# Kernel optimization log

Measured on AMD Instinct MI355X. Metric: run time of the kernel, lower is better.

## Reference

```python
import math
import jax
import jax.numpy as jnp
from jax import lax

D_MODEL = 1024
BATCH = 16
SEQ = 4096
DEPTH = 1

GRID_W = 64
CTX_LEN = 256
NORM_EPS = 1e-6

POOL_WINDOWS = (2, 4, 8, 16)
N_POOL_GROUPS = 4
POOL_WIDTH = D_MODEL
POOL_GROUP = POOL_WIDTH // N_POOL_GROUPS

SSD_EXPAND = 2
D_INNER = SSD_EXPAND * D_MODEL
HEAD_DIM = 64
N_HEADS = D_INNER // HEAD_DIM
D_STATE = 128
N_BC_GROUPS = 4
CONV_K = 4
CONV_LEFT = CONV_K // 2
CHUNK = 128
N_DIR = 2
SSD_NORM_GROUPS = N_BC_GROUPS
CONV_DIM = D_INNER + 2 * N_BC_GROUPS * D_STATE

N_BRANCH = 2
OFF_POOL_V = 0
OFF_POOL_Z = OFF_POOL_V + POOL_WIDTH
OFF_SSD_Z = OFF_POOL_Z + POOL_WIDTH
OFF_GATE = OFF_SSD_Z + D_INNER
OFF_XBC = OFF_GATE + N_BRANCH * D_MODEL
OFF_DT = OFF_XBC + CONV_DIM
IN_COLS = OFF_DT + N_DIR * N_HEADS


def rmsnorm(x, w):
    xf = x.astype(jnp.float32)
    y = xf * lax.rsqrt(jnp.mean(xf * xf, axis=-1, keepdims=True) + NORM_EPS)
    return (y * w.astype(jnp.float32)).astype(x.dtype)


def adaln(cond, w_ada, b_ada):
    mod = jax.nn.silu(cond) @ w_ada + b_ada
    return jnp.split(mod, 3, axis=-1)


def centred_dwconv(u, w, b):
    l = u.shape[1]
    up = jnp.pad(u, ((0, 0), (CONV_LEFT, CONV_K - 1 - CONV_LEFT), (0, 0)))
    out = up[:, 0:l] * w[0]
    for k in range(1, CONV_K):
        out = out + up[:, k:k + l] * w[k]
    return out + b


def box_mean(v, k, axis):
    n = v.shape[axis]
    lo, hi = k // 2, k - 1 - k // 2
    cs = jnp.cumsum(v.astype(jnp.float32), axis=axis)
    pad = [(0, 0)] * v.ndim
    pad[axis] = (1, 0)
    cs = jnp.pad(cs, pad)
    t = jnp.arange(n)
    i_hi = jnp.minimum(t + hi + 1, n)
    i_lo = jnp.maximum(t - lo, 0)
    s = jnp.take(cs, i_hi, axis=axis) - jnp.take(cs, i_lo, axis=axis)
    shape = [1] * v.ndim
    shape[axis] = n
    cnt = (i_hi - i_lo).astype(jnp.float32).reshape(shape)
    return (s / cnt).astype(v.dtype)


def pool_mixer(v, pool_w, pool_scale, rows):
    b, l, _ = v.shape
    diffs = []
    for gi, k in enumerate(POOL_WINDOWS):
        vg = v[..., gi * POOL_GROUP:(gi + 1) * POOL_GROUP]
        if rows is None:
            m = box_mean(vg, k, 1)
        else:
            vg2 = vg.reshape(b, rows, GRID_W, POOL_GROUP)
            m = box_mean(box_mean(vg2, k, 1), k, 2).reshape(b, l, POOL_GROUP)
        diffs.append(m - vg)
    d = jnp.stack(diffs, axis=2)
    y = jnp.einsum('blgi,gio->blgo', d, pool_w).reshape(b, l, POOL_WIDTH)
    return y * pool_scale


def ssd_prep(xbc_raw, dt_raw, conv_w, conv_b, dt_bias, a_log):
    b, l, _ = xbc_raw.shape
    xbc = jax.nn.silu(centred_dwconv(xbc_raw, conv_w, conv_b))
    bc = N_BC_GROUPS * D_STATE
    xs = xbc[..., :D_INNER].reshape(b, l, N_HEADS, HEAD_DIM)
    Bm = xbc[..., D_INNER:D_INNER + bc].reshape(b, l, N_BC_GROUPS, D_STATE)
    Cm = xbc[..., D_INNER + bc:].reshape(b, l, N_BC_GROUPS, D_STATE)
    dt = jax.nn.softplus((dt_raw.reshape(b, l, N_DIR, N_HEADS) + dt_bias).astype(jnp.float32))
    A = -jnp.exp(a_log.astype(jnp.float32))
    return xs, Bm, Cm, dt, A


def ssd_scan(xs, dt, A, Bm, Cm, h0, with_output):
    b, l, h, p = xs.shape
    g, n = Bm.shape[2], Bm.shape[3]
    r = h // g
    nc = l // CHUNK
    a_cs = jnp.cumsum((dt * A).reshape(b, nc, CHUNK, g, r), axis=2)
    xdt = (xs * dt[..., None].astype(xs.dtype)).reshape(b, nc, CHUNK, g, r, p)
    Br = Bm.reshape(b, nc, CHUNK, g, n)
    a_last = a_cs[:, :, -1]
    to_end = jnp.exp(a_last[:, :, None] - a_cs).astype(xs.dtype)
    states = jnp.einsum('bcjgn,bcjgrp->bcgrpn', Br, xdt * to_end[..., None])
    chunk_decay = jnp.exp(a_last).astype(xs.dtype)
    if h0 is None:
        h0 = jnp.zeros((b, h, p, n), xs.dtype)

    def step(carry, inp):
        s, d = inp
        nxt = d[..., None, None] * carry + s
        return nxt, (carry if with_output else None)

    h_final, h_start = lax.scan(step, h0.reshape(b, g, r, p, n),
                                (jnp.moveaxis(states, 1, 0), jnp.moveaxis(chunk_decay, 1, 0)))
    h_final = h_final.reshape(b, h, p, n)
    if not with_output:
        return None, h_final
    h_start = jnp.moveaxis(h_start, 0, 1)
    Cr = Cm.reshape(b, nc, CHUNK, g, n)
    seg = a_cs[:, :, :, None] - a_cs[:, :, None]
    lower = jnp.tril(jnp.ones((CHUNK, CHUNK), dtype=bool))[:, :, None, None]
    L = jnp.exp(jnp.where(lower, seg, -jnp.inf)).astype(xs.dtype)
    cb = jnp.einsum('bcign,bcjgn->bcijg', Cr, Br)
    y_diag = jnp.einsum('bcijgr,bcjgrp->bcigrp', cb[..., None] * L, xdt)
    y_off = jnp.einsum('bcign,bcgrpn->bcigrp', Cr, h_start) * jnp.exp(a_cs).astype(xs.dtype)[..., None]
    return (y_diag + y_off).reshape(b, l, h, p), h_final


def bidir_ssd(xs, dt, A, Bm, Cm, h0_f, h0_b, with_output):
    fl = lambda t: jnp.flip(t, axis=1)
    y_f, st_f = ssd_scan(xs, dt[:, :, 0], A[0], Bm, Cm, h0_f, with_output)
    y_b, st_b = ssd_scan(fl(xs), fl(dt[:, :, 1]), A[1], fl(Bm), fl(Cm), h0_b, with_output)
    y = (y_f + fl(y_b)) if with_output else None
    return y, st_f, st_b


def gated_group_rmsnorm(y, z, w):
    b, l, d = y.shape
    u = (y * jax.nn.silu(z)).astype(jnp.float32).reshape(b, l, SSD_NORM_GROUPS, d // SSD_NORM_GROUPS)
    u = u * lax.rsqrt(jnp.mean(u * u, axis=-1, keepdims=True) + NORM_EPS)
    return (u.reshape(b, l, d) * w.astype(jnp.float32)).astype(y.dtype)


def mixer(h, w_in, b_merge, pool_w, pool_scale, conv_w, conv_b, dt_bias, a_log, d_skip, ssd_norm,
          w_proj_pool, w_proj_ssd, w_out, h0_f, h0_b, rows):
    b, l, _ = h.shape
    proj = h @ w_in
    v = proj[..., OFF_POOL_V:OFF_POOL_Z]
    z_pool = proj[..., OFF_POOL_Z:OFF_SSD_Z]
    z_ssd = proj[..., OFF_SSD_Z:OFF_GATE]
    gates = jax.nn.sigmoid(proj[..., OFF_GATE:OFF_XBC] + b_merge)
    xbc_raw = proj[..., OFF_XBC:OFF_DT]
    dt_raw = proj[..., OFF_DT:]
    y_pool = pool_mixer(v, pool_w, pool_scale, rows) * jax.nn.silu(z_pool)
    xs, Bm, Cm, dt, A = ssd_prep(xbc_raw, dt_raw, conv_w, conv_b, dt_bias, a_log)
    y_ssd, st_f, st_b = bidir_ssd(xs, dt, A, Bm, Cm, h0_f, h0_b, True)
    y_ssd = (y_ssd + d_skip[:, None] * xs).reshape(b, l, D_INNER)
    y_ssd = gated_group_rmsnorm(y_ssd, z_ssd, ssd_norm)
    merged = gates[..., :D_MODEL] * (y_pool @ w_proj_pool) + gates[..., D_MODEL:] * (y_ssd @ w_proj_ssd)
    return merged @ w_out, st_f, st_b


def context_states(hc, w_in, conv_w, conv_b, dt_bias, a_log):
    proj = hc @ w_in[:, OFF_XBC:]
    xs, Bm, Cm, dt, A = ssd_prep(proj[..., :CONV_DIM], proj[..., CONV_DIM:], conv_w, conv_b, dt_bias, a_log)
    _, st_f, st_b = bidir_ssd(xs, dt, A, Bm, Cm, None, None, False)
    return st_f, st_b


def _normal(key, shape, scale):
    return jax.random.normal(key, shape, jnp.float32) * scale


def setup_inputs(seed: int = 0) -> dict:
    key = jax.random.key(seed)
    ks = jax.random.split(key, 24)
    D = D_MODEL
    dt0 = jnp.exp(jax.random.uniform(ks[12], (DEPTH, N_DIR, N_HEADS), jnp.float32,
                                     minval=math.log(1e-3), maxval=math.log(1e-1)))
    return {
        'x': _normal(ks[0], (BATCH, SEQ, D), 1.0),
        'c': _normal(ks[1], (BATCH, D), 1.0),
        'ctx': _normal(ks[2], (BATCH, CTX_LEN, D), 1.0),
        'c_ctx': _normal(ks[3], (D,), 1.0),
        'w_ada': _normal(ks[4], (DEPTH, D, 3 * D), 0.5 * D ** -0.5),
        'b_ada': _normal(ks[5], (DEPTH, 3 * D), 0.02),
        'norm_pre': 1.0 + _normal(ks[6], (DEPTH, D), 0.05),
        'norm_post': 1.0 + _normal(ks[7], (DEPTH, D), 0.05),
        'w_in': _normal(ks[8], (DEPTH, D, IN_COLS), D ** -0.5),
        'b_merge': _normal(ks[9], (DEPTH, N_BRANCH * D), 0.02),
        'pool_w': _normal(ks[10], (DEPTH, N_POOL_GROUPS, POOL_GROUP, POOL_GROUP), POOL_GROUP ** -0.5),
        'pool_scale': 1.0 + _normal(ks[11], (DEPTH, POOL_WIDTH), 0.05),
        'conv_w': _normal(ks[13], (DEPTH, CONV_K, CONV_DIM), CONV_K ** -0.5),
        'conv_b': _normal(ks[14], (DEPTH, CONV_DIM), 0.02),
        'dt_bias': dt0 + jnp.log(-jnp.expm1(-dt0)),
        'a_log': jnp.log(jax.random.uniform(ks[15], (DEPTH, N_DIR, N_HEADS), jnp.float32, minval=1.0, maxval=16.0)),
        'd_skip': 1.0 + _normal(ks[16], (DEPTH, N_HEADS), 0.05),
        'ssd_norm': 1.0 + _normal(ks[17], (DEPTH, D_INNER), 0.05),
        'w_proj_pool': _normal(ks[18], (DEPTH, POOL_WIDTH, D), POOL_WIDTH ** -0.5),
        'w_proj_ssd': _normal(ks[19], (DEPTH, D_INNER, D), D_INNER ** -0.5),
        'w_out': _normal(ks[20], (DEPTH, D, D), D ** -0.5),
    }


def reference(x, c, ctx, c_ctx, w_ada, b_ada, norm_pre, norm_post, w_in, b_merge, pool_w, pool_scale,
              conv_w, conv_b, dt_bias, a_log, d_skip, ssd_norm, w_proj_pool, w_proj_ssd, w_out):
    rows = x.shape[1] // GRID_W
    for layer in range(DEPTH):
        shift, scale, gate = adaln(c[:, None, :], w_ada[layer], b_ada[layer])
        shift_c, scale_c, gate_c = adaln(c_ctx, w_ada[layer], b_ada[layer])
        hc = rmsnorm(ctx, norm_pre[layer]) * (1.0 + scale_c) + shift_c
        if layer + 1 < DEPTH:
            out_c, st_f, st_b = mixer(hc, w_in[layer], b_merge[layer], pool_w[layer], pool_scale[layer],
                                      conv_w[layer], conv_b[layer], dt_bias[layer], a_log[layer],
                                      d_skip[layer], ssd_norm[layer], w_proj_pool[layer],
                                      w_proj_ssd[layer], w_out[layer], None, None, None)
            ctx_next = ctx + gate_c * rmsnorm(out_c, norm_post[layer])
        else:
            st_f, st_b = context_states(hc, w_in[layer], conv_w[layer], conv_b[layer],
                                        dt_bias[layer], a_log[layer])
            ctx_next = ctx
        hx = rmsnorm(x, norm_pre[layer]) * (1.0 + scale) + shift
        out_x, _, _ = mixer(hx, w_in[layer], b_merge[layer], pool_w[layer], pool_scale[layer],
                            conv_w[layer], conv_b[layer], dt_bias[layer], a_log[layer],
                            d_skip[layer], ssd_norm[layer], w_proj_pool[layer],
                            w_proj_ssd[layer], w_out[layer], st_f, st_b, rows)
        x = x + gate * rmsnorm(out_x, norm_post[layer])
        ctx = ctx_next
    return x
```

## Files before the change

### kernel.hip

```cpp
#include <hip/hip_runtime.h>
#include <hip/hip_cooperative_groups.h>
#include <cstdio>
#include <cstdint>
namespace cg = cooperative_groups;
namespace pg8 {
#define PG8_LAS __attribute__((address_space(3)))
typedef unsigned short bf16_t;
typedef short bf16x8 __attribute__((ext_vector_type(8)));
typedef float f32x4 __attribute__((ext_vector_type(4)));
typedef unsigned u32x4 __attribute__((ext_vector_type(4)));
constexpr int BM = 256, BK = 64, HALF = 128, HTB = HALF * BK * 2  , STAGE_BYTES = 8 * HTB, NXCD = 8, WGM = 8;

__host__ __device__ __forceinline__ int lds_byte(int r, int c) { const int st = (r >> 4) * 2 + (c >> 5), rr = r & 15, cc = c & 31, ob = rr * 64 + cc * 2; return st * 1024 + (ob ^ (((ob >> 9) & 1) << 5)); }
__host__ __device__ __forceinline__ void stage_rc(int b, int& R, int& C) { const int st = b / 1024, sb = b % 1024, swz = sb ^ (((sb >> 9) & 1) << 5); R = (st >> 1) * 16 + swz / 64; C = (st & 1) * 32 + (swz % 64) / 2; }
__host__ __device__ __forceinline__ int perm32(int rho) { const int n = rho >> 4, i = rho & 15; return 8 * (i >> 2) + 4 * n + (i & 3); }

struct Unit { int pm, pn; };
struct Gemm { const bf16_t* A; const bf16_t* Bt; int lda, ldb, K, a_pn_off; };
struct StaticOrder {
    int nM, nN, nwg, G, c;
    __host__ __device__ void init(int M, int N, int G_, int c_) { nM = M / BM; nN = N / BM; nwg = nM * nN; G = G_; c = c_; }
    __host__ __device__ bool next(int i, Unit& u) const {
        const long L = (long)i * G + c; if (L >= nwg) return false;
        int wgid = (int)L; { const int q = nwg / NXCD, r = nwg % NXCD, xcd = wgid % NXCD, off = wgid / NXCD; wgid = (xcd < r ? xcd * (q + 1) : r * (q + 1) + (xcd - r) * q) + off; }
        const int nig = WGM * nN, gid = wgid / nig, fm = gid * WGM, gsz = (nM - fm) < WGM ? (nM - fm) : WGM;
        u.pm = fm + ((wgid % nig) % gsz); u.pn = (wgid % nig) / gsz; return true;
    }
    __device__ __forceinline__ void a_ready(const Unit&) const {}
    __device__ __forceinline__ void done(const Unit&) const {}
};
typedef float f32x2_cv __attribute__((ext_vector_type(2)));
typedef __bf16 bf16x2_cv __attribute__((ext_vector_type(2)));
__device__ __forceinline__ unsigned cvt_pk_bf16(float lo, float hi) { const f32x2_cv v = {lo, hi}; const bf16x2_cv b = __builtin_convertvector(v, bf16x2_cv); return __builtin_bit_cast(unsigned, b); }
template <class Epi, class Sched, bool ALIGN_EPI = false, bool SP2 = false>
__device__ __forceinline__ void gemm_phase(PG8_LAS unsigned char* lds, const Gemm g, const Sched& S, const Epi& E, int tid_in) {
    int tid_l = tid_in; asm volatile("" : "+v"(tid_l));
    const int tid = tid_l, wid = __builtin_amdgcn_readfirstlane(tid >> 6), lane = tid & 63, wr = wid >> 2, wc = wid & 3, fr = lane & 15, fq = lane >> 4;
    const int K = g.K, nt = K / BK;
    unsigned voffA[2], voffB[2];
#pragma unroll
    for (int i = 0; i < 2; ++i) { int R, C; stage_rc(tid * 16 + i * 8192, R, C); const int Rb = Epi::PERM ? ((R & ~31) + perm32(R & 31)) : R;
        voffA[i] = (unsigned)(R * g.lda + C) * 2u; voffB[i] = (unsigned)(Rb * g.ldb + C) * 2u; }
    const size_t kstep = (size_t)(BK * 2);
    const size_t hstepA = (size_t)HALF * g.lda * 2, hstepB = (size_t)HALF * g.ldb * 2;
    const size_t tstepA = 2 * hstepA, tstepB = 2 * hstepB, pnoffA = (size_t)g.a_pn_off * 2;
    const unsigned ldsw = (unsigned)wid * 1024u;
    const int aoff = lds_byte(wr * 64 + fr, fq * 8), boff = lds_byte(wc * 32 + fr, fq * 8);
#define PG8_SA(b, h) (((b) * 2 + (h)) * HTB)
#define PG8_SB(b, h) ((4 + (b) * 2 + (h)) * HTB)
#define PG8_STAGE(bufoff, gbase, voff) do { _Pragma("unroll") for (int _i = 0; _i < 2; ++_i) \
        __builtin_amdgcn_global_load_lds((const unsigned*)((const char*)(gbase) + (voff)[_i]), (PG8_LAS unsigned*)(lds + (bufoff) + ldsw + _i * 8192), 16, 0, 0); } while (0)
#define PG8_LDA(dst, b, h) do { _Pragma("unroll") for (int m = 0; m < 4; ++m) _Pragma("unroll") for (int k = 0; k < 2; ++k) dst[m][k] = *(const PG8_LAS bf16x8*)(lds + PG8_SA(b, h) + aoff + m * 2048 + k * 1024); } while (0)
#define PG8_LDB(dst, b, h) do { _Pragma("unroll") for (int n = 0; n < 2; ++n) _Pragma("unroll") for (int k = 0; k < 2; ++k) dst[n][k] = *(const PG8_LAS bf16x8*)(lds + PG8_SB(b, h) + boff + n * 2048 + k * 1024); } while (0)
#define PG8_MMA(ai, bj, At, Bt) do { __builtin_amdgcn_s_setprio(1); _Pragma("unroll") for (int m = 0; m < 4; ++m) _Pragma("unroll") for (int n = 0; n < 2; ++n) _Pragma("unroll") for (int k = 0; k < 2; ++k) \
        acc[ai][bj][m][n] = __builtin_amdgcn_mfma_f32_16x16x32_bf16(Bt[n][k], At[m][k], acc[ai][bj][m][n], 0, 0, 0); __builtin_amdgcn_s_setprio(0); } while (0)
#define PG8_WAIT_V(n) asm volatile("s_waitcnt vmcnt(" #n ")" ::: "memory")
#define PG8_WAIT_L(n) asm volatile("s_waitcnt lgkmcnt(" #n ")" ::: "memory")
#define PG8_BAR __builtin_amdgcn_s_barrier()
#define PG8_SCHED __builtin_amdgcn_sched_barrier(0)
    Unit cur, nxt; int ui = 0;
    if (!S.next(0, cur)) return;
    f32x4 acc[2][2][4][2];
#pragma unroll
    for (int a = 0; a < 2; ++a)
#pragma unroll
        for (int b = 0; b < 2; ++b)
#pragma unroll
            for (int m = 0; m < 4; ++m)
#pragma unroll
                for (int n = 0; n < 2; ++n) acc[a][b][m][n] = (f32x4){0.f, 0.f, 0.f, 0.f};
    bf16x8 At[4][2], B0[2][2], B1[2][2];
    const char* cA = (const char*)g.A + (size_t)cur.pm * tstepA + (size_t)cur.pn * pnoffA; const char* cB = (const char*)g.Bt + (size_t)cur.pn * tstepB;
    S.a_ready(cur);
    if constexpr (SP2) {
        PG8_STAGE(PG8_SB(0, 0), cB, voffB); PG8_STAGE(PG8_SB(0, 1), cB + hstepB, voffB); PG8_STAGE(PG8_SA(0, 0), cA, voffA); PG8_STAGE(PG8_SA(0, 1), cA + hstepA, voffA);
        if (wr == 1) PG8_BAR;
        PG8_WAIT_V(2); PG8_BAR;
        PG8_STAGE(PG8_SB(1, 0), cB + kstep, voffB); PG8_STAGE(PG8_SA(1, 0), cA + kstep, voffA); PG8_STAGE(PG8_SB(1, 1), cB + hstepB + kstep, voffB);
        PG8_WAIT_V(6); PG8_BAR;
    } else {
        PG8_STAGE(PG8_SB(0, 0), cB, voffB); PG8_STAGE(PG8_SA(0, 0), cA, voffA); PG8_STAGE(PG8_SB(0, 1), cB + hstepB, voffB); PG8_STAGE(PG8_SA(0, 1), cA + hstepA, voffA);
        if (wr == 1) PG8_BAR;
        PG8_WAIT_V(4); PG8_BAR;
        PG8_STAGE(PG8_SB(1, 0), cB + kstep, voffB); PG8_STAGE(PG8_SA(1, 0), cA + kstep, voffA); PG8_STAGE(PG8_SB(1, 1), cB + hstepB + kstep, voffB);
        PG8_WAIT_V(6); PG8_BAR;
    }
    for (;;) {
        const bool has_next = S.next(ui + 1, nxt);
        const char* nA = has_next ? (const char*)g.A + (size_t)nxt.pm * tstepA + (size_t)nxt.pn * pnoffA : cA; const char* nB = has_next ? (const char*)g.Bt + (size_t)nxt.pn * tstepB : cB;
        for (int t = 0; t < nt; t += 2) {
            const bool last = (t == nt - 2);
            const char* a1 = cA + (size_t)(t + 1) * kstep;
            const char* a2 = last ? nA : cA + (size_t)(t + 2) * kstep; const char* b2 = last ? nB : cB + (size_t)(t + 2) * kstep;
            const char* a3 = a2 + kstep; const char* b3 = b2 + kstep;
            if (last && has_next) S.a_ready(nxt);
            if constexpr (SP2) {
            PG8_LDB(B0, 0, 0); PG8_LDB(B1, 0, 1); PG8_SCHED; PG8_LDA(At, 0, 0); PG8_STAGE(PG8_SA(1, 1), a1 + hstepA, voffA);
            PG8_WAIT_V(8); PG8_WAIT_L(0); PG8_BAR; PG8_MMA(0, 0, At, B0); PG8_MMA(0, 1, At, B1); PG8_BAR; PG8_SCHED;
            PG8_LDA(At, 0, 1); PG8_STAGE(PG8_SB(0, 0), b2, voffB); PG8_STAGE(PG8_SB(0, 1), b2 + hstepB, voffB); PG8_STAGE(PG8_SA(0, 0), a2, voffA);
            PG8_WAIT_V(8); PG8_WAIT_L(0); PG8_BAR; PG8_MMA(1, 0, At, B0); PG8_MMA(1, 1, At, B1); PG8_BAR; PG8_SCHED;
            PG8_LDB(B0, 1, 0); PG8_LDB(B1, 1, 1); PG8_SCHED; PG8_LDA(At, 1, 0); PG8_STAGE(PG8_SA(0, 1), a2 + hstepA, voffA);
            PG8_WAIT_V(8); PG8_WAIT_L(0); PG8_BAR; PG8_MMA(0, 0, At, B0); PG8_MMA(0, 1, At, B1); PG8_BAR; PG8_SCHED;
            PG8_LDA(At, 1, 1); PG8_STAGE(PG8_SB(1, 0), b3, voffB); PG8_STAGE(PG8_SB(1, 1), b3 + hstepB, voffB); PG8_STAGE(PG8_SA(1, 0), a3, voffA);
            PG8_WAIT_V(8); PG8_WAIT_L(0); PG8_BAR; PG8_MMA(1, 0, At, B0); PG8_MMA(1, 1, At, B1); PG8_BAR; PG8_SCHED;
            } else {
            PG8_LDB(B0, 0, 0); PG8_SCHED; PG8_LDA(At, 0, 0); PG8_STAGE(PG8_SA(1, 1), a1 + hstepA, voffA);
            PG8_WAIT_L(8); PG8_BAR; PG8_WAIT_L(0); PG8_MMA(0, 0, At, B0); PG8_BAR; PG8_SCHED;
            PG8_LDB(B1, 0, 1); PG8_STAGE(PG8_SB(0, 0), b2, voffB);
            PG8_BAR; PG8_WAIT_L(0); PG8_MMA(0, 1, At, B1); PG8_BAR;
            PG8_LDA(At, 0, 1); PG8_STAGE(PG8_SA(0, 0), a2, voffA);
            PG8_BAR; PG8_WAIT_L(0); PG8_MMA(1, 0, At, B0); PG8_BAR; PG8_SCHED;
            PG8_STAGE(PG8_SB(0, 1), b2 + hstepB, voffB);
            PG8_WAIT_V(6); PG8_BAR; PG8_MMA(1, 1, At, B1); PG8_BAR;
            PG8_LDB(B0, 1, 0); PG8_SCHED; PG8_LDA(At, 1, 0); PG8_STAGE(PG8_SA(0, 1), a2 + hstepA, voffA);
            PG8_WAIT_L(8); PG8_BAR; PG8_WAIT_L(0); PG8_MMA(0, 0, At, B0); PG8_BAR; PG8_SCHED;
            PG8_LDB(B1, 1, 1); PG8_STAGE(PG8_SB(1, 0), b3, voffB);
            PG8_BAR; PG8_WAIT_L(0); PG8_MMA(0, 1, At, B1); PG8_BAR;
            PG8_LDA(At, 1, 1); PG8_STAGE(PG8_SA(1, 0), a3, voffA);
            PG8_BAR; PG8_WAIT_L(0); PG8_MMA(1, 0, At, B0); PG8_BAR; PG8_SCHED;
            PG8_STAGE(PG8_SB(1, 1), b3 + hstepB, voffB);
            PG8_WAIT_V(6); PG8_BAR; PG8_MMA(1, 1, At, B1); PG8_BAR;
            }
        }
        if constexpr (ALIGN_EPI) { if (wr == 0) PG8_BAR; }
        if constexpr (!Epi::AFTER_DRAIN) { E(acc, cur, wr, wc, fr, fq); S.done(cur); }
        if (!has_next) break;
#pragma unroll
        for (int a = 0; a < 2; ++a)
#pragma unroll
            for (int b = 0; b < 2; ++b)
#pragma unroll
                for (int m = 0; m < 4; ++m)
#pragma unroll
                    for (int n = 0; n < 2; ++n) acc[a][b][m][n] = (f32x4){0.f, 0.f, 0.f, 0.f};
        cur = nxt; cA = nA; cB = nB; ++ui;
        if constexpr (ALIGN_EPI) { if (wr == 1) PG8_BAR; }
    }
    PG8_WAIT_V(0);
    if constexpr (!ALIGN_EPI) { if (wr == 0) PG8_BAR; }
    PG8_BAR;
    if constexpr (Epi::AFTER_DRAIN) { E.fused(acc, cur, wr, wc, fr, fq, lds, wid, lane); S.done(cur); }
#undef PG8_SA
#undef PG8_SB
#undef PG8_STAGE
#undef PG8_LDA
#undef PG8_LDB
#undef PG8_MMA
#undef PG8_WAIT_V
#undef PG8_WAIT_L
#undef PG8_BAR
#undef PG8_SCHED
}
}
using pg8::bf16_t; using pg8::bf16x8; using pg8::f32x4; using pg8::u32x4; using pg8::cvt_pk_bf16;
#define LAS __attribute__((address_space(3)))
#define GAS __attribute__((address_space(1)))
typedef unsigned u32x2 __attribute__((ext_vector_type(2)));
#define DI __device__ __forceinline__

constexpr int D = 1024, BATCH = 16, SEQ = 4096, CTXL = 256, NH = 32;
constexpr int INP = 9472;
constexpr int NB = 8, T = NB * SEQ, NGRP = BATCH / NB, CT = BATCH * CTXL;
constexpr float EPS = 1e-6f;
constexpr int NTHR = 512;
constexpr int LDS_BYTES = 147456;

constexpr size_t MiB = 1u << 20;
constexpr size_t al256(size_t x) { return (x + 255) & ~(size_t)255; }
constexpr size_t WS_WIN = 0;
constexpr size_t WS_WPP = WS_WIN + al256((size_t)INP * 1024 * 2);
constexpr size_t WS_WPS = WS_WPP + 2 * MiB;
constexpr size_t WS_WO = WS_WPS + 4 * MiB;
constexpr size_t WS_PW = WS_WO + 2 * MiB;
constexpr size_t WS_MOD = WS_PW + MiB / 2;
constexpr size_t WS_HC = WS_MOD + al256(17 * 3072 * 4);
constexpr size_t WS_CXBC = WS_HC + (size_t)CT * 1024 * 2;
constexpr size_t WS_CDT = WS_CXBC + (size_t)CT * 3072 * 2;
constexpr size_t WS_CXT = WS_CDT + (size_t)CT * 64 * 4;
constexpr size_t WS_CBT = WS_CXT + (size_t)CT * 2048 * 2;
constexpr size_t WS_CDTV = WS_CBT + (size_t)CT * 512 * 2;
constexpr size_t WS_CACS = WS_CDTV + (size_t)2 * CT * 32 * 4;
constexpr size_t WS_HX = WS_CACS + (size_t)2 * CT * 32 * 4;
constexpr size_t WS_V = WS_HX + (size_t)T * 1024 * 2;
constexpr size_t WS_SZS = WS_V + (size_t)T * 1024 * 2;
constexpr size_t WS_GATES = WS_SZS + (size_t)T * 2048 * 2;
constexpr size_t WS_XBC = WS_GATES + (size_t)T * 2048 * 2;
constexpr size_t WS_DTR = WS_XBC + (size_t)T * 3072 * 2;
constexpr size_t WS_XT = WS_DTR + (size_t)T * 64 * 4;
constexpr size_t WS_CG = WS_XT + (size_t)T * 2048 * 2;
constexpr size_t WS_BT = WS_CG + (size_t)T * 512 * 2;
constexpr size_t WS_GT = WS_BT + (size_t)T * 512 * 2;
constexpr size_t WS_DTV = WS_GT + (size_t)T * 512 * 2;
constexpr size_t WS_ACS = WS_DTV + (size_t)2 * T * 32 * 4;
constexpr size_t WS_END = WS_ACS + (size_t)2 * T * 32 * 4;
constexpr size_t WS_BAR = al256(WS_END);
constexpr size_t WS_YF = WS_XBC, WS_YP = WS_XBC + (size_t)T * 2048 * 2, WS_YB = WS_HX, WS_MRG = WS_HX;
static_assert(WS_BAR + 16384 <= 1024 * MiB, "workspace map");

DI float bflo(unsigned w) { return __uint_as_float(w << 16); }
DI float bfhi(unsigned w) { return __uint_as_float(w & 0xffff0000u); }
DI float silu_f(float x) { return x * __builtin_amdgcn_rcpf(1.f + __expf(-x)); }
DI float sigm_f(float x) { return __builtin_amdgcn_rcpf(1.f + __expf(-x)); }
DI float wave_sum(float v, int lane) {
#pragma unroll
    for (int o = 1; o < 64; o <<= 1) v += __int_as_float(__builtin_amdgcn_ds_bpermute((lane ^ o) << 2, __float_as_int(v)));
    return v;
}
DI u32x4 pack8(const float* o) { u32x4 w; w.x = cvt_pk_bf16(o[0], o[1]); w.y = cvt_pk_bf16(o[2], o[3]); w.z = cvt_pk_bf16(o[4], o[5]); w.w = cvt_pk_bf16(o[6], o[7]); return w; }
DI void unpack8(u32x4 w, float* o) { o[0] = bflo(w.x); o[1] = bfhi(w.x); o[2] = bflo(w.y); o[3] = bfhi(w.y); o[4] = bflo(w.z); o[5] = bfhi(w.z); o[6] = bflo(w.w); o[7] = bfhi(w.w); }
#define MFMA16(a, b, c) __builtin_amdgcn_mfma_f32_16x16x32_bf16((a), (b), (c), 0, 0, 0)

DI int fresh_lane() { unsigned m = ~0u; asm volatile("" : "+s"(m)); int l = (int)__builtin_amdgcn_mbcnt_hi(m, __builtin_amdgcn_mbcnt_lo(m, 0u)); asm volatile("" : "+v"(l)); return l; }
struct EpiInProj {
    static constexpr bool PERM = true, AFTER_DRAIN = false;
    bf16_t *V, *SZP, *SZS, *GATES, *XBC; float* DT; const float* b_merge; int pn_base;
    __device__ __forceinline__ void operator()(const f32x4 (&acc)[2][2][4][2], const pg8::Unit& u, int wr, int wc, int, int) const { const int ln_ = fresh_lane(), fr = ln_ & 15, fq = ln_ >> 4;
        const int pn = u.pn + pn_base; int mode, ldc, colt; bf16_t* O;
        if (pn < 4) { mode = 0; O = V; ldc = 1024; colt = pn * 256; }
        else if (pn < 8) { mode = 1; O = SZP; ldc = 1024; colt = (pn - 4) * 256; }
        else if (pn < 16) { mode = 1; O = SZS; ldc = 2048; colt = (pn - 8) * 256; }
        else if (pn < 24) { mode = 2; O = GATES; ldc = 2048; colt = (pn - 16) * 256; }
        else if (pn < 36) { mode = 0; O = XBC; ldc = 3072; colt = (pn - 24) * 256; }
        else { mode = 3; O = nullptr; ldc = 64; colt = 0; }
        const int row0 = u.pm * 256 + wr * 64 + fr;
        if (mode == 3) {
            if (wc < 2) {
#pragma unroll
                for (int ai = 0; ai < 2; ++ai)
#pragma unroll
                    for (int m = 0; m < 4; ++m) { float* rp = DT + (size_t)(row0 + ai * 128 + m * 16) * 64 + wc * 32 + 8 * fq;
                        *(GAS f32x4*)rp = acc[ai][0][m][0]; *(GAS f32x4*)(rp + 4) = acc[ai][0][m][1]; }
            }
            return;
        }
        const int col0 = colt + wc * 32 + 8 * fq;
#define INPROJ_WALK(...) \
        _Pragma("unroll") for (int ai = 0; ai < 2; ++ai) _Pragma("unroll") for (int m = 0; m < 4; ++m) { bf16_t* rowp = O + (size_t)(row0 + ai * 128 + m * 16) * ldc + col0; \
            _Pragma("unroll") for (int bj = 0; bj < 2; ++bj) { f32x4 v0 = acc[ai][bj][m][0], v1 = acc[ai][bj][m][1]; __VA_ARGS__ \
                u32x4 w; w.x = cvt_pk_bf16(v0[0], v0[1]); w.y = cvt_pk_bf16(v0[2], v0[3]); w.z = cvt_pk_bf16(v1[0], v1[1]); w.w = cvt_pk_bf16(v1[2], v1[3]); \
                *(GAS u32x4*)(rowp + bj * 128) = w; } asm volatile("" ::: "memory"); }
        if (mode == 0) { INPROJ_WALK() }
        else if (mode == 1) { INPROJ_WALK(_Pragma("unroll") for (int e = 0; e < 4; ++e) { v0[e] = silu_f(v0[e]); v1[e] = silu_f(v1[e]); }) }
        else { f32x4 bm[2][2];
            _Pragma("unroll") for (int bj = 0; bj < 2; ++bj) { bm[bj][0] = *(const GAS f32x4*)(b_merge + col0 + bj * 128); bm[bj][1] = *(const GAS f32x4*)(b_merge + col0 + bj * 128 + 4); }
            INPROJ_WALK({ _Pragma("unroll") for (int e = 0; e < 4; ++e) { v0[e] = sigm_f(v0[e] + bm[bj][0][e]); v1[e] = sigm_f(v1[e] + bm[bj][1][e]); } }) }
#undef INPROJ_WALK
    }
};
#define EPI_WALK(...) \
    const int row0_ = u.pm * 256 + wr * 64 + fr, col0_ = u.pn * 256 + wc * 32 + 8 * fq; \
    _Pragma("unroll") for (int ai = 0; ai < 2; ++ai) _Pragma("unroll") for (int m = 0; m < 4; ++m) { const size_t row = (size_t)(row0_ + ai * 128 + m * 16); \
    _Pragma("unroll") for (int bj = 0; bj < 2; ++bj) { const int col = col0_ + bj * 128; const f32x4 v0 = acc[ai][bj][m][0], v1 = acc[ai][bj][m][1]; __VA_ARGS__ } asm volatile("" ::: "memory"); }

#define EPI_ROW(g_) ((size_t)(row0_ + ((g_) >> 2) * 128 + ((g_) & 3) * 16))
struct EpiPool {
    static constexpr bool PERM = true, AFTER_DRAIN = false;
    bf16_t* YP; const bf16_t* SZP; const float* pscale;
    __device__ __forceinline__ void operator()(const f32x4 (&acc)[2][2][4][2], const pg8::Unit& u, int wr, int wc, int, int) const { const int ln_ = fresh_lane(), fr = ln_ & 15, fq = ln_ >> 4;
        const int row0_ = u.pm * 256 + wr * 64 + fr, col0_ = u.pn * 256 + wc * 32 + 8 * fq;
        f32x4 ps[2][2];
#pragma unroll
        for (int bj = 0; bj < 2; ++bj) { ps[bj][0] = *(const GAS f32x4*)(pscale + col0_ + bj * 128); ps[bj][1] = *(const GAS f32x4*)(pscale + col0_ + bj * 128 + 4); }
        u32x4 cur[2], nxt[2];
#pragma unroll
        for (int bj = 0; bj < 2; ++bj) { cur[bj] = *(const GAS u32x4*)(SZP + EPI_ROW(0) * 1024 + col0_ + bj * 128); nxt[bj] = cur[bj]; }
#pragma unroll
        for (int g = 0; g < 8; ++g) { const int ai = g >> 2, m = g & 3;
            if (g < 7) {
#pragma unroll
                for (int bj = 0; bj < 2; ++bj) nxt[bj] = *(const GAS u32x4*)(SZP + EPI_ROW(g + 1) * 1024 + col0_ + bj * 128); }
            asm volatile("" ::: "memory");
#pragma unroll
            for (int bj = 0; bj < 2; ++bj) { const f32x4 v0 = acc[ai][bj][m][0], v1 = acc[ai][bj][m][1]; float z[8]; unpack8(cur[bj], z); float o[8];
#pragma unroll
                for (int e = 0; e < 4; ++e) { o[e] = v0[e] * ps[bj][0][e] * z[e]; o[4 + e] = v1[e] * ps[bj][1][e] * z[4 + e]; }
                *(GAS u32x4*)(YP + EPI_ROW(g) * 1024 + col0_ + bj * 128) = pack8(o); }
#pragma unroll
            for (int bj = 0; bj < 2; ++bj) cur[bj] = nxt[bj]; }
    }
};
struct EpiM1 {
    static constexpr bool PERM = true, AFTER_DRAIN = false;
    float* TMP; const bf16_t* GATES;
    __device__ __forceinline__ void operator()(const f32x4 (&acc)[2][2][4][2], const pg8::Unit& u, int wr, int wc, int, int) const { const int ln_ = fresh_lane(), fr = ln_ & 15, fq = ln_ >> 4;
        const int row0_ = u.pm * 256 + wr * 64 + fr, col0_ = u.pn * 256 + wc * 32 + 8 * fq;
        u32x4 cur[2], nxt[2];
#pragma unroll
        for (int bj = 0; bj < 2; ++bj) { cur[bj] = *(const GAS u32x4*)(GATES + EPI_ROW(0) * 2048 + col0_ + bj * 128); nxt[bj] = cur[bj]; }
#pragma unroll
        for (int g = 0; g < 8; ++g) { const int ai = g >> 2, m = g & 3;
            if (g < 7) {
#pragma unroll
                for (int bj = 0; bj < 2; ++bj) nxt[bj] = *(const GAS u32x4*)(GATES + EPI_ROW(g + 1) * 2048 + col0_ + bj * 128); }
            asm volatile("" ::: "memory");
#pragma unroll
            for (int bj = 0; bj < 2; ++bj) { const f32x4 v0 = acc[ai][bj][m][0], v1 = acc[ai][bj][m][1]; float gt[8]; unpack8(cur[bj], gt); f32x4 o0, o1;
#pragma unroll
                for (int e = 0; e < 4; ++e) { o0[e] = v0[e] * gt[e]; o1[e] = v1[e] * gt[4 + e]; }
                float* tp = TMP + EPI_ROW(g) * 1024 + col0_ + bj * 128; *(GAS f32x4*)tp = o0; *(GAS f32x4*)(tp + 4) = o1; }
#pragma unroll
            for (int bj = 0; bj < 2; ++bj) cur[bj] = nxt[bj]; }
    }
};
struct EpiM2 {
    static constexpr bool PERM = true, AFTER_DRAIN = false;
    const float* TMP; const bf16_t* GATES; bf16_t* MRG;
    __device__ __forceinline__ void operator()(const f32x4 (&acc)[2][2][4][2], const pg8::Unit& u, int wr, int wc, int, int) const { const int ln_ = fresh_lane(), fr = ln_ & 15, fq = ln_ >> 4;
        const int row0_ = u.pm * 256 + wr * 64 + fr, col0_ = u.pn * 256 + wc * 32 + 8 * fq;
        u32x4 cg_[2], ng_[2]; f32x4 ct_[2][2], nt_[2][2];
#pragma unroll
        for (int bj = 0; bj < 2; ++bj) { cg_[bj] = *(const GAS u32x4*)(GATES + EPI_ROW(0) * 2048 + 1024 + col0_ + bj * 128); const float* tp = TMP + EPI_ROW(0) * 1024 + col0_ + bj * 128; ct_[bj][0] = *(const GAS f32x4*)tp; ct_[bj][1] = *(const GAS f32x4*)(tp + 4);
            ng_[bj] = cg_[bj]; nt_[bj][0] = ct_[bj][0]; nt_[bj][1] = ct_[bj][1]; }
#pragma unroll
        for (int g = 0; g < 8; ++g) { const int ai = g >> 2, m = g & 3;
            if (g < 7) {
#pragma unroll
                for (int bj = 0; bj < 2; ++bj) { ng_[bj] = *(const GAS u32x4*)(GATES + EPI_ROW(g + 1) * 2048 + 1024 + col0_ + bj * 128); const float* tp = TMP + EPI_ROW(g + 1) * 1024 + col0_ + bj * 128; nt_[bj][0] = *(const GAS f32x4*)tp; nt_[bj][1] = *(const GAS f32x4*)(tp + 4); } }
            asm volatile("" ::: "memory");
#pragma unroll
            for (int bj = 0; bj < 2; ++bj) { const f32x4 v0 = acc[ai][bj][m][0], v1 = acc[ai][bj][m][1]; float gt[8]; unpack8(cg_[bj], gt); float o[8];
#pragma unroll
                for (int e = 0; e < 4; ++e) { o[e] = ct_[bj][0][e] + v0[e] * gt[e]; o[4 + e] = ct_[bj][1][e] + v1[e] * gt[4 + e]; }
                *(GAS u32x4*)(MRG + EPI_ROW(g) * 1024 + col0_ + bj * 128) = pack8(o); }
#pragma unroll
            for (int bj = 0; bj < 2; ++bj) { cg_[bj] = ng_[bj]; ct_[bj][0] = nt_[bj][0]; ct_[bj][1] = nt_[bj][1]; } }
    }
};
struct EpiF32 {
    static constexpr bool PERM = true, AFTER_DRAIN = false;
    float* O;
    __device__ __forceinline__ void operator()(const f32x4 (&acc)[2][2][4][2], const pg8::Unit& u, int wr, int wc, int, int) const { const int ln_ = fresh_lane(), fr = ln_ & 15, fq = ln_ >> 4;
        EPI_WALK({ *(GAS f32x4*)(O + row * 1024 + col) = v0; *(GAS f32x4*)(O + row * 1024 + col + 4) = v1; })
    }
};
DI void transpose_item(const float* W, int K, int N, bf16_t* WT, int ldo, int row_off, LAS float* scr, int item, int lane) {
    const int nblk = N / 32, kb = item / nblk, nb = item % nblk, k0 = 64 * kb, n0 = 32 * nb;
#pragma unroll 8
    for (int i = 0; i < 32; ++i) { const int kk = 2 * i + (lane >> 5); scr[kk * 33 + (lane & 31)] = ((const GAS float*)W)[(size_t)(k0 + kk) * N + n0 + (lane & 31)]; }
    asm volatile("s_waitcnt lgkmcnt(0)" ::: "memory");
    const int c = lane & 7;
#pragma unroll
    for (int j = 0; j < 4; ++j) { const int n = (lane >> 3) + 8 * j; const LAS float* s = scr + (8 * c) * 33 + n;
        u32x4 o; o.x = cvt_pk_bf16(s[0 * 33], s[1 * 33]); o.y = cvt_pk_bf16(s[2 * 33], s[3 * 33]); o.z = cvt_pk_bf16(s[4 * 33], s[5 * 33]); o.w = cvt_pk_bf16(s[6 * 33], s[7 * 33]);
        *(GAS u32x4*)(WT + (size_t)(row_off + n0 + n) * ldo + k0 + 8 * c) = o; }
    asm volatile("s_waitcnt lgkmcnt(0)" ::: "memory");
}
DI void mod_item(LAS unsigned char* lds, const float* c, const float* c_ctx, const float* w_ada, const float* b_ada, float* MOD, int item, int tid) {
    LAS float* sS = (LAS float*)lds;
    LAS float* sP = (LAS float*)(lds + 17 * 1024 * 4);
    for (int i = tid; i < 17 * 1024; i += NTHR) { const float v = i < 16 * 1024 ? ((const GAS float*)c)[i] : ((const GAS float*)c_ctx)[i - 16 * 1024]; sS[i] = silu_f(v); }
    __syncthreads();
    const int col = tid & 63, kseg = tid >> 6, n = item * 64 + col;
    float acc[17];
#pragma unroll
    for (int r = 0; r < 17; ++r) acc[r] = 0.f;
    for (int k = kseg * 128; k < kseg * 128 + 128; ++k) { const float w = ((const GAS float*)w_ada)[(size_t)k * 3072 + n];
#pragma unroll
        for (int r = 0; r < 17; ++r) acc[r] += sS[r * 1024 + k] * w; }
#pragma unroll
    for (int r = 0; r < 17; ++r) sP[(kseg * 17 + r) * 64 + col] = acc[r];
    __syncthreads();
    for (int i = tid; i < 17 * 64; i += NTHR) { const int r = i >> 6, cc = i & 63; float s = ((const GAS float*)b_ada)[item * 64 + cc];
#pragma unroll
        for (int q = 0; q < 8; ++q) s += sP[(q * 17 + r) * 64 + cc];
        ((GAS float*)MOD)[r * 3072 + item * 64 + cc] = s; }
    __syncthreads();
}
DI void modnorm_row(const float* xrow, const float* npre, const float* mod, bf16_t* orow, int lane) {
    f32x4 v[4]; float ss = 0.f;
#pragma unroll
    for (int j = 0; j < 4; ++j) { v[j] = *(const GAS f32x4*)(xrow + 4 * lane + 256 * j); ss += (v[j].x * v[j].x + v[j].y * v[j].y) + (v[j].z * v[j].z + v[j].w * v[j].w); }
    const float rstd = rsqrtf(wave_sum(ss, lane) * (1.f / 1024.f) + EPS);
#pragma unroll
    for (int j = 0; j < 4; ++j) { const int c0 = 4 * lane + 256 * j; const f32x4 w = *(const GAS f32x4*)(npre + c0), sh = *(const GAS f32x4*)(mod + c0), sc = *(const GAS f32x4*)(mod + 1024 + c0);
        f32x4 o;
#pragma unroll
        for (int e = 0; e < 4; ++e) o[e] = v[j][e] * rstd * w[e] * (1.f + sc[e]) + sh[e];
        u32x2 p; p.x = cvt_pk_bf16(o[0], o[1]); p.y = cvt_pk_bf16(o[2], o[3]); *(GAS u32x2*)(orow + c0) = p; }
}
DI void final_row(float* yrow, const float* xrow, const float* npost, const float* gate, int lane) {
    f32x4 v[4]; float ss = 0.f;
#pragma unroll
    for (int j = 0; j < 4; ++j) { v[j] = *(const GAS f32x4*)(yrow + 4 * lane + 256 * j); ss += (v[j].x * v[j].x + v[j].y * v[j].y) + (v[j].z * v[j].z + v[j].w * v[j].w); }
    const float rstd = rsqrtf(wave_sum(ss, lane) * (1.f / 1024.f) + EPS);
#pragma unroll
    for (int j = 0; j < 4; ++j) { const int c0 = 4 * lane + 256 * j; const f32x4 w = *(const GAS f32x4*)(npost + c0), g = *(const GAS f32x4*)(gate + c0), x = *(const GAS f32x4*)(xrow + c0);
        f32x4 o;
#pragma unroll
        for (int e = 0; e < 4; ++e) o[e] = x[e] + g[e] * (v[j][e] * rstd * w[e]);
        *(GAS f32x4*)(yrow + c0) = o; }
}
DI void gnorm_item(bf16_t* yf, const bf16_t* yb, const bf16_t* szs, const float* w, int lane) {
    float a[8], b[8], z[8], u[8]; unpack8(*(const GAS u32x4*)(yf + lane * 8), a); unpack8(*(const GAS u32x4*)(yb + lane * 8), b); unpack8(*(const GAS u32x4*)(szs + lane * 8), z);
    float ss = 0.f;
#pragma unroll
    for (int e = 0; e < 8; ++e) { u[e] = (a[e] + b[e]) * z[e]; ss += u[e] * u[e]; }
    const float r = rsqrtf(wave_sum(ss, lane) * (1.f / 512.f) + EPS);
    const f32x4 w0 = *(const GAS f32x4*)(w + lane * 8), w1 = *(const GAS f32x4*)(w + lane * 8 + 4);
    float o[8];
#pragma unroll
    for (int e = 0; e < 4; ++e) { o[e] = u[e] * r * w0[e]; o[4 + e] = u[4 + e] * r * w1[e]; }
    *(GAS u32x4*)(yf + lane * 8) = pack8(o);
}

constexpr int RS = 272;
DI void conv_xs_wave(LAS unsigned char* wl, const bf16_t* src, int L, int c, int hb, bf16_t* dst_tile, const float* conv_w, const float* conv_b, int lane) {
    const int cp = lane & 31, th = lane >> 5, ch = hb * 64 + 2 * cp;
    float w0[4], w1[4];
#pragma unroll
    for (int k = 0; k < 4; ++k) { w0[k] = ((const GAS float*)conv_w)[k * 3072 + ch]; w1[k] = ((const GAS float*)conv_w)[k * 3072 + ch + 1]; }
    const float b0 = ((const GAS float*)conv_b)[ch], b1 = ((const GAS float*)conv_b)[ch + 1];
    const int t0 = c * 128 + th * 64 - 2;
    unsigned raw[67];
#pragma unroll
    for (int r = 0; r < 67; ++r) { const int t = t0 + r; raw[r] = 0u; if (t >= 0 && t < L) raw[r] = *(const GAS unsigned*)(src + (size_t)t * 3072 + ch); }
#pragma unroll
    for (int blk = 0; blk < 8; ++blk) { float o0[8], o1[8];
#pragma unroll
        for (int u = 0; u < 8; ++u) { float s0 = b0, s1 = b1;
#pragma unroll
            for (int k = 0; k < 4; ++k) { s0 += w0[k] * bflo(raw[blk * 8 + u + k]); s1 += w1[k] * bfhi(raw[blk * 8 + u + k]); }
            o0[u] = silu_f(s0); o1[u] = silu_f(s1); }
        *(LAS u32x4*)(wl + (2 * cp) * RS + (th * 64 + blk * 8) * 2) = pack8(o0);
        *(LAS u32x4*)(wl + (2 * cp + 1) * RS + (th * 64 + blk * 8) * 2) = pack8(o1); }
    asm volatile("s_waitcnt lgkmcnt(0)" ::: "memory");
#pragma unroll
    for (int q = 0; q < 16; ++q) { const int row = q * 4 + (lane >> 4), cb = (lane & 15) * 16;
        *(GAS u32x4*)((char*)dst_tile + row * 256 + cb) = *(const LAS u32x4*)(wl + row * RS + cb); }
    asm volatile("s_waitcnt lgkmcnt(0)" ::: "memory");
}
DI void conv_bc_item(LAS unsigned char* lds, const bf16_t* src, int L, int c, int g, bf16_t* bt_tile, bf16_t* cg_rows, bf16_t* gt_tile, const float* conv_w, const float* conv_b, int tid) {
    LAS unsigned char* sB = lds; LAS unsigned char* sC = lds + 128 * RS;
    {
        const int p_ = tid & 127, tq = tid >> 7, mat = p_ >> 6, n2 = 2 * (p_ & 63), ch = 2048 + mat * 512 + g * 128 + n2;
        LAS unsigned char* sM = mat ? sC : sB;
        float w0[4], w1[4];
#pragma unroll
        for (int k = 0; k < 4; ++k) { w0[k] = ((const GAS float*)conv_w)[k * 3072 + ch]; w1[k] = ((const GAS float*)conv_w)[k * 3072 + ch + 1]; }
        const float b0 = ((const GAS float*)conv_b)[ch], b1 = ((const GAS float*)conv_b)[ch + 1];
        unsigned raw[4][11];
#pragma unroll
        for (int ps = 0; ps < 4; ++ps)
#pragma unroll
            for (int r = 0; r < 11; ++r) { const int t = c * 128 + (ps * 4 + tq) * 8 - 2 + r; raw[ps][r] = 0u; if (t >= 0 && t < L) raw[ps][r] = *(const GAS unsigned*)(src + (size_t)t * 3072 + ch); }
#pragma unroll
        for (int ps = 0; ps < 4; ++ps) { const int tk0 = (ps * 4 + tq) * 8; float o0[8], o1[8];
#pragma unroll
            for (int u = 0; u < 8; ++u) { float s0 = b0, s1 = b1;
#pragma unroll
                for (int k = 0; k < 4; ++k) { s0 += w0[k] * bflo(raw[ps][u + k]); s1 += w1[k] * bfhi(raw[ps][u + k]); }
                o0[u] = silu_f(s0); o1[u] = silu_f(s1);
                *(LAS unsigned*)(sM + (tk0 + u) * RS + n2 * 2) = cvt_pk_bf16(o0[u], o1[u]); }
            if (mat == 0) { const int cb_ = ((tk0 >> 5) * 64 + ((tk0 >> 3) & 3) * 16) * 16;
                *(GAS u32x4*)((char*)bt_tile + ((n2 >> 4) * 4096 + cb_ + (n2 & 15) * 16)) = pack8(o0); *(GAS u32x4*)((char*)bt_tile + (((n2 + 1) >> 4) * 4096 + cb_ + ((n2 + 1) & 15) * 16)) = pack8(o1); } }
    }
    __syncthreads();
    if (cg_rows) {
#pragma unroll
        for (int q = 0; q < 4; ++q) { const int f = tid + 512 * q, rb = f >> 8, ks = (f >> 6) & 3, ln = f & 63;
            *(GAS u32x4*)((char*)cg_rows + f * 16) = *(const LAS u32x4*)(sC + (rb * 16 + (ln & 15)) * RS + (ks * 32 + (ln >> 4) * 8) * 2); } }
    if (gt_tile) { const int wid = tid >> 6, lane = tid & 63, fr = lane & 15, fq = lane >> 4;
        f32x4 acc[8];
#pragma unroll
        for (int jb = 0; jb < 8; ++jb) acc[jb] = (f32x4){0.f, 0.f, 0.f, 0.f};
#pragma unroll
        for (int ks = 0; ks < 4; ++ks) { const bf16x8 cf = *(const LAS bf16x8*)(sC + (16 * wid + fr) * RS + (ks * 32 + fq * 8) * 2);
#pragma unroll
            for (int jb = 0; jb < 8; ++jb) { const bf16x8 bfr = *(const LAS bf16x8*)(sB + (jb * 16 + fr) * RS + (ks * 32 + fq * 8) * 2); acc[jb] = MFMA16(bfr, cf, acc[jb]); } }
#pragma unroll
        for (int jb = 0; jb < 8; ++jb) { u32x2 p; p.x = cvt_pk_bf16(acc[jb][0], acc[jb][1]); p.y = cvt_pk_bf16(acc[jb][2], acc[jb][3]);
            *(GAS u32x2*)((char*)gt_tile + ((wid * 4 + (jb >> 1)) * 1024 + (((jb & 1) * 2 + (fq >> 1)) * 16 + fr) * 16 + (fq & 1) * 8)) = p; } }
    __syncthreads();
}
constexpr float LOG2E = 1.4426950408889634f;
DI void dt_item(LAS unsigned char* lds, const float* dtr, int L, int c, float* dtv, float* acs, size_t dir_stride, const float* dt_bias, const float* a_log, int tid) {
    LAS float* sTot = (LAS float*)lds;
    const int col = tid & 63, seg = tid >> 6, dir = col >> 5, h = col & 31;
    const float bias = ((const GAS float*)dt_bias)[col], A = -__expf(((const GAS float*)a_log)[col]);
    float dtl[16], cs[16];
#pragma unroll
    for (int u = 0; u < 16; ++u) { const float x = ((const GAS float*)dtr)[(size_t)(c * 128 + seg * 16 + u) * 64 + col] + bias; dtl[u] = x > 20.f ? x : log1pf(expf(x)); }
    float run = 0.f;
    if (dir == 0) {
#pragma unroll
        for (int u = 0; u < 16; ++u) { run += dtl[u] * A; cs[u] = run; }
    } else {
#pragma unroll
        for (int u = 15; u >= 0; --u) { run += dtl[u] * A; cs[u] = run; }
    }
    sTot[seg * 64 + col] = run;
    __syncthreads();
    float off = 0.f;
#pragma unroll
    for (int s = 0; s < 8; ++s) { const float v = sTot[s * 64 + col]; if (dir == 0 ? (s < seg) : (s > seg)) off += v; }
    const size_t o = (size_t)dir * dir_stride + (size_t)h * L + c * 128 + seg * 16;
#pragma unroll
    for (int q = 0; q < 4; ++q) { *(GAS f32x4*)(dtv + o + 4 * q) = (f32x4){dtl[4 * q], dtl[4 * q + 1], dtl[4 * q + 2], dtl[4 * q + 3]};
        *(GAS f32x4*)(acs + o + 4 * q) = (f32x4){(cs[4 * q] + off) * LOG2E, (cs[4 * q + 1] + off) * LOG2E, (cs[4 * q + 2] + off) * LOG2E, (cs[4 * q + 3] + off) * LOG2E}; }
    __syncthreads();
}
DI void pool_wave(LAS unsigned char* wl, const bf16_t* v, bf16_t* dd, int r, int gi, int cq, int lane) {
    LAS float* sV = (LAS float*)wl;
    const int k = 2 << gi, lo = k >> 1, hi = k - 1 - lo;
    const int c8 = lane & 7, wq = lane >> 3, ch = gi * 256 + cq * 64 + c8 * 8;
    const int r_lo = max(r - lo, 0), r_hi = min(r + hi + 1, 64);
    const float inv_r = 1.f / (float)(r_hi - r_lo);
    float acc[8][8]; u32x4 ctr[8];
#pragma unroll
    for (int q = 0; q < 8; ++q) { ctr[q] = (u32x4){0u, 0u, 0u, 0u};
#pragma unroll
        for (int e = 0; e < 8; ++e) acc[q][e] = 0.f; }
    for (int rr = r_lo; rr < r_hi; ++rr) { u32x4 x[8];
#pragma unroll
        for (int q = 0; q < 8; ++q) x[q] = *(const GAS u32x4*)(v + ((size_t)(rr * 64 + wq * 8 + q) * 1024 + ch));
#pragma unroll
        for (int q = 0; q < 8; ++q) { float f[8]; unpack8(x[q], f);
#pragma unroll
            for (int e = 0; e < 8; ++e) acc[q][e] += f[e];
            if (rr == r) ctr[q] = x[q]; } }
#pragma unroll
    for (int q = 0; q < 8; ++q) { LAS float* p = sV + (wq * 8 + q) * 68 + c8 * 8;
        *(LAS f32x4*)p = (f32x4){acc[q][0] * inv_r, acc[q][1] * inv_r, acc[q][2] * inv_r, acc[q][3] * inv_r};
        *(LAS f32x4*)(p + 4) = (f32x4){acc[q][4] * inv_r, acc[q][5] * inv_r, acc[q][6] * inv_r, acc[q][7] * inv_r}; }
    asm volatile("s_waitcnt lgkmcnt(0)" ::: "memory");
    const int wb = wq * 8;
    f32x4 s0 = (f32x4){0.f, 0.f, 0.f, 0.f}, s1 = s0;
    for (int ww = max(wb - lo, 0); ww < min(wb + hi + 1, 64); ++ww) { const LAS float* p = sV + ww * 68 + c8 * 8; s0 += *(const LAS f32x4*)p; s1 += *(const LAS f32x4*)(p + 4); }
#pragma unroll
    for (int q = 0; q < 8; ++q) { const int w = wb + q, w_lo = max(w - lo, 0), w_hi = min(w + hi + 1, 64);
        const float inv_w = 1.f / (float)(w_hi - w_lo); float cv[8]; unpack8(ctr[q], cv); float o[8];
#pragma unroll
        for (int e = 0; e < 4; ++e) { o[e] = s0[e] * inv_w - cv[e]; o[4 + e] = s1[e] * inv_w - cv[4 + e]; }
        *(GAS u32x4*)(dd + ((size_t)(r * 64 + w) * 1024 + ch)) = pack8(o);
        if (q < 7) { const int wa = w + 1 + hi, ws_ = w - lo;
            if (wa < 64) { const LAS float* p = sV + wa * 68 + c8 * 8; s0 += *(const LAS f32x4*)p; s1 += *(const LAS f32x4*)(p + 4); }
            if (ws_ >= 0) { const LAS float* p = sV + ws_ * 68 + c8 * 8; s0 -= *(const LAS f32x4*)p; s1 -= *(const LAS f32x4*)(p + 4); } } }
    asm volatile("s_waitcnt lgkmcnt(0)" ::: "memory");
}
#define LDS_BARRIER() do { asm volatile("s_waitcnt lgkmcnt(0)" ::: "memory"); __builtin_amdgcn_s_barrier(); asm volatile("" ::: "memory"); } while (0)
DI void ssd_phase(LAS unsigned char* lds, const unsigned char* ws, const float* d_skip_p, int b0, int vcu, int G, int tid_in) {
    int tid_l = tid_in; asm volatile("" : "+v"(tid_l));
    const int tid = tid_l, wid = __builtin_amdgcn_readfirstlane(tid >> 6), lane = tid & 63, fr = lane & 15, fq = lane >> 4;
    constexpr int TILE = 64 * RS, OFF_HB = 2 * TILE, OFF_SC = 4 * TILE;
    const unsigned lb = (unsigned)(size_t)lds;
    unsigned a_frag = lb + fr * RS + fq * 16, a_f = lb + OFF_SC + fq * 32, a_xw = lb + (tid >> 3) * RS + (tid & 7) * 32, a_hw = lb + OFF_HB + fr * RS + wid * 32 + fq * 8,
             a_ai = lb + OFF_SC + 512 + (wid * 16 + fr) * 4, a_sc = lb + OFF_SC;
    asm volatile("" : "+v"(a_frag), "+v"(a_f), "+v"(a_xw), "+v"(a_hw), "+v"(a_ai), "+v"(a_sc));
    unsigned ln_bt = wid * 4096 + lane * 16, ln_xt = tid * 32;
    asm volatile("" : "+v"(ln_bt), "+v"(ln_xt));
#define LN_DA() ({ unsigned t_ = ln_xt; asm volatile("" : "+v"(t_)); t_ >> 3; })
#define LN_Y() ({ unsigned t_ = ln_bt; asm volatile("" : "+v"(t_)); ((t_ >> 12) << 16) | (((t_ >> 4) & 15u) << 12) | (((t_ >> 8) & 3u) << 3); })
#define XTF(q, pb, ks) (*(const LAS bf16x8*)(a_frag + ((q) * TILE + (pb) * 16 * RS + (ks) * 64)))
#define HBF(q, pb, ks) (*(const LAS bf16x8*)(a_frag + (OFF_HB + (q) * TILE + (pb) * 16 * RS + (ks) * 64)))
#define SCV(q, arr, ks, half) (*(const LAS f32x4*)(a_f + ((q) * 2048 + (arr) * 512 + (ks) * 128 + (half) * 16)))
    for (int pair = vcu; pair < NB * 32; pair += G) {
        const int hh = pair & 7, g = (pair >> 3) & 3, bl = pair >> 5, h = g * 8 + hh, bg = b0 + bl;
        const float dsk = ((const GAS float*)d_skip_p)[h];
        f32x4 accH[2][4];
        u32x4 xt0[2], xt1[2]; bf16x8 bt[2][4], gt[2][4], cgf[2][4]; float r_dt[2], r_acs[2], r_alast[2], r_ref[2];
#pragma unroll
        for (int q = 0; q < 2; ++q) { xt0[q] = (u32x4){0u, 0u, 0u, 0u}; xt1[q] = xt0[q]; r_dt[q] = 0.f; r_acs[q] = 0.f; r_alast[q] = 0.f; r_ref[q] = 0.f;
#pragma unroll
            for (int k = 0; k < 4; ++k) { accH[q][k] = (f32x4){0.f, 0.f, 0.f, 0.f}; bt[q][k] = (bf16x8){0, 0, 0, 0, 0, 0, 0, 0}; gt[q][k] = bt[q][k]; cgf[q][k] = bt[q][k]; } }
#define UNI(v_) asm volatile("" : "+s"(v_))
#define SSD_LOAD_XT_DA(q, s_) do { const int s__ = (s_); unsigned xo, dof, aof; \
        if (s__ < 2) { const int cc = q == 0 ? s__ : 1 - s__; xo = (unsigned)WS_CXT + (unsigned)((bg * 2 + cc) * 2048 + h * 64) * 256u; const unsigned o = ((unsigned)((q * 16 + bg) * 32 + h) * 256u + cc * 128) * 4u; dof = (unsigned)WS_CDTV + o; aof = (unsigned)WS_CACS + o; } \
        else { const int c_ = q == 0 ? s__ - 2 : 33 - s__; xo = (unsigned)WS_XT + (unsigned)((bl * 32 + c_) * 2048 + h * 64) * 256u; const unsigned o = ((unsigned)((q * NB + bl) * 32 + h) * 4096u + c_ * 128) * 4u; dof = (unsigned)WS_DTV + o; aof = (unsigned)WS_ACS + o; } \
        UNI(xo); UNI(dof); UNI(aof); const unsigned char* xp = ws + xo; const unsigned char* dp = ws + dof; const unsigned char* ap = ws + aof; \
        xt0[q] = *(const GAS u32x4*)(xp + ln_xt); xt1[q] = *(const GAS u32x4*)(xp + ln_xt + 16); \
        if (tid < 128) { const unsigned ln_da = LN_DA(); r_dt[q] = *(const GAS float*)(dp + ln_da); r_acs[q] = *(const GAS float*)(ap + ln_da); r_ref[q] = *(const GAS float*)(ap + (q == 0 ? (ln_da | 124u) : (ln_da & ~124u))); } r_alast[q] = *(const GAS float*)(ap + (q == 0 ? 127 * 4 : 0)); } while (0)
#define SSD_LOAD_BT(q, s_) do { const int s__ = (s_); unsigned bo; \
        if (s__ < 2) { const int cc = q == 0 ? s__ : 1 - s__; bo = (unsigned)WS_CBT + (unsigned)((bg * 2 + cc) * 512 + g * 128) * 256u; } \
        else { const int c_ = q == 0 ? s__ - 2 : 33 - s__; bo = (unsigned)WS_BT + (unsigned)((bl * 32 + c_) * 512 + g * 128) * 256u; } \
        UNI(bo); const unsigned char* bp = ws + bo; \
        _Pragma("unroll") for (int ks = 0; ks < 4; ++ks) bt[q][ks] = *(const GAS bf16x8*)(bp + ln_bt + ks * 1024); } while (0)
#define SSD_LOAD_GT_CG(q, s_) do { const int c_ = q == 0 ? (s_) - 2 : 33 - (s_); \
        unsigned go = (unsigned)WS_GT + (unsigned)(((bl * 32 + c_) * 4 + g) * 128) * 256u, co = (unsigned)WS_CG + (unsigned)(((bl * 32 + c_) * 4 + g) * 128) * 256u; \
        UNI(go); UNI(co); const unsigned char* gp = ws + go; const unsigned char* cp_ = ws + co; \
        _Pragma("unroll") for (int ks = 0; ks < 4; ++ks) { gt[q][ks] = *(const GAS bf16x8*)(gp + ln_bt + ks * 1024); cgf[q][ks] = *(const GAS bf16x8*)(cp_ + ln_bt + ks * 1024); } } while (0)
        SSD_LOAD_XT_DA(0, 0); SSD_LOAD_XT_DA(1, 0); SSD_LOAD_BT(0, 0); SSD_LOAD_BT(1, 0);
        for (int s = 0; s < 34; ++s) {
            float alast[2];
#pragma unroll
            for (int q = 0; q < 2; ++q) {
                *(LAS u32x4*)(a_xw + q * TILE) = xt0[q]; *(LAS u32x4*)(a_xw + (q * TILE + 16)) = xt1[q];
#pragma unroll
                for (int pb = 0; pb < 4; ++pb) { u32x2 pk; pk.x = cvt_pk_bf16(accH[q][pb][0], accH[q][pb][1]); pk.y = cvt_pk_bf16(accH[q][pb][2], accH[q][pb][3]);
                    *(LAS u32x2*)(a_hw + (q * TILE + pb * 16 * RS)) = pk; }
                alast[q] = r_alast[q];
                if (tid < 128) { const unsigned a_sw = a_sc + LN_DA(); *(LAS float*)(a_sw + q * 2048) = r_dt[q]; *(LAS float*)(a_sw + (q * 2048 + 512)) = r_acs[q]; *(LAS float*)(a_sw + (q * 2048 + 1024)) = r_dt[q] * __builtin_amdgcn_exp2f(alast[q] - r_acs[q]);
                    *(LAS float*)(a_sw + (q * 2048 + 1536)) = r_dt[q] * __builtin_amdgcn_exp2f(r_ref[q] - r_acs[q]); }
            }
            LDS_BARRIER();
            if (s + 1 < 34) { SSD_LOAD_XT_DA(0, s + 1); SSD_LOAD_XT_DA(1, s + 1); }
            if (s >= 2) {
#pragma unroll
              for (int q = 0; q < 2; ++q) {
                const int c_ = q == 0 ? s - 2 : 33 - s;
                f32x4 accD[4];
#pragma unroll
                for (int pb = 0; pb < 4; ++pb) accD[pb] = (f32x4){0.f, 0.f, 0.f, 0.f};
                int i_l = wid * 16 + fr; asm volatile("" : "+v"(i_l)); const int i = i_l;
                const float acs_i = *(const LAS float*)(a_ai + q * 2048);
                const float ei = __builtin_amdgcn_exp2f(acs_i);
#pragma unroll
                for (int ks = 0; ks < 4; ++ks)
#pragma unroll
                    for (int pb = 0; pb < 4; ++pb) { const bf16x8 a = HBF(q, pb, ks); accD[pb] = MFMA16(a, cgf[q][ks], accD[pb]); }
#pragma unroll
                for (int pb = 0; pb < 4; ++pb) accD[pb] *= ei;
                const int ksd = wid >> 1;
#pragma unroll
                for (int ks = 0; ks < 4; ++ks) {
                    if (q == 0 ? (ks < ksd) : (ks > ksd)) {
                        const float R = *(const LAS float*)(a_sc + (q * 2048 + 512 + (q == 0 ? 32 * ks + 31 : 32 * ks) * 4));
                        const float rowf = __builtin_amdgcn_exp2f(acs_i - R);
                        const f32x4 c0 = SCV(q, 3, ks, 0), c1 = SCV(q, 3, ks, 1);
                        float gv[8]; unpack8(__builtin_bit_cast(u32x4, gt[q][ks]), gv); float mv[8];
#pragma unroll
                        for (int e = 0; e < 4; ++e) { mv[e] = gv[e] * (c0[e] * rowf); mv[4 + e] = gv[4 + e] * (c1[e] * rowf); }
                        const bf16x8 mf = __builtin_bit_cast(bf16x8, pack8(mv));
#pragma unroll
                        for (int pb = 0; pb < 4; ++pb) { const bf16x8 a = XTF(q, pb, ks); accD[pb] = MFMA16(a, mf, accD[pb]); }
                    } else if (ks == ksd) {
                        const int j0 = ks * 32 + fq * 8;
                        const f32x4 a0 = SCV(q, 1, ks, 0), a1 = SCV(q, 1, ks, 1), d0 = SCV(q, 0, ks, 0), d1 = SCV(q, 0, ks, 1);
                        float gv[8]; unpack8(__builtin_bit_cast(u32x4, gt[q][ks]), gv); float mv[8];
#pragma unroll
                        for (int e = 0; e < 8; ++e) { const int j = j0 + e; const float aj = e < 4 ? a0[e & 3] : a1[e & 3], dj = e < 4 ? d0[e & 3] : d1[e & 3];
                            const bool valid = q == 0 ? (j <= i) : (j >= i);
                            float val = gv[e] * __builtin_amdgcn_exp2f(acs_i - aj) * dj; if (q == 0 && j == i) val += dsk;
                            mv[e] = valid ? val : 0.f; }
                        const bf16x8 mf = __builtin_bit_cast(bf16x8, pack8(mv));
#pragma unroll
                        for (int pb = 0; pb < 4; ++pb) { const bf16x8 a = XTF(q, pb, ks); accD[pb] = MFMA16(a, mf, accD[pb]); }
                    }
                }
                unsigned yo = (unsigned)(q == 0 ? WS_YF : WS_YB) + ((unsigned)(bl * 4096 + c_ * 128) * 2048u + h * 64) * 2u; UNI(yo);
                unsigned char* yrow = (unsigned char*)ws + yo + LN_Y();
#pragma unroll
                for (int pb = 0; pb < 4; ++pb) { u32x2 pk; pk.x = cvt_pk_bf16(accD[pb][0], accD[pb][1]); pk.y = cvt_pk_bf16(accD[pb][2], accD[pb][3]);
                    *(GAS u32x2*)(yrow + pb * 32) = pk; }
                if (s + 1 < 34) SSD_LOAD_GT_CG(q, s + 1);
              }
            } else if (s + 1 >= 2) { SSD_LOAD_GT_CG(0, s + 1); SSD_LOAD_GT_CG(1, s + 1); }
#pragma unroll
            for (int q = 0; q < 2; ++q) {
                const float dec = __builtin_amdgcn_exp2f(alast[q]);
#pragma unroll
                for (int pb = 0; pb < 4; ++pb) accH[q][pb] *= dec;
#pragma unroll
                for (int ks = 0; ks < 4; ++ks) {
                    const f32x4 w0 = SCV(q, 2, ks, 0), w1 = SCV(q, 2, ks, 1);
                    float bv[8]; unpack8(__builtin_bit_cast(u32x4, bt[q][ks]), bv);
#pragma unroll
                    for (int e = 0; e < 4; ++e) { bv[e] *= w0[e]; bv[4 + e] *= w1[e]; }
                    const bf16x8 bw = __builtin_bit_cast(bf16x8, pack8(bv));
#pragma unroll
                    for (int pb = 0; pb < 4; ++pb) { const bf16x8 xf = XTF(q, pb, ks); accH[q][pb] = MFMA16(bw, xf, accH[q][pb]); } }
                if (s + 1 < 34) SSD_LOAD_BT(q, s + 1);
            }
            LDS_BARRIER();
        }
#undef SSD_LOAD_XT_DA
#undef SSD_LOAD_BT
#undef SSD_LOAD_GT_CG
#undef UNI
#undef LN_DA
#undef LN_Y
#undef XTF
#undef HBF
#undef SCV
    }
}

#define RLX_AGENT __ATOMIC_RELAXED, __HIP_MEMORY_SCOPE_AGENT
#define XB_TMO      128
#define XB_XCNT(j)  (256  + 64 * (j))
#define XB_XSUB(j)  (1280 + 64 * (j))
#define XB_XGEN(j)  (2304 + 64 * (j))
#define XB_TOP      3328
#define XB_TOPGEN   3392
#define XCD_BAR_WORDS 3456
#define XB_SPIN_CAP (1u << 18)

__device__ __forceinline__ unsigned xb_ld(unsigned* p)              { return __hip_atomic_load(p, __ATOMIC_RELAXED, __HIP_MEMORY_SCOPE_AGENT); }
__device__ __forceinline__ unsigned xb_add(unsigned* p, unsigned v) { return __hip_atomic_fetch_add(p, v, __ATOMIC_RELAXED, __HIP_MEMORY_SCOPE_AGENT); }
__device__ __forceinline__ unsigned xb_xcc_id() { return (unsigned)__builtin_amdgcn_s_getreg((3 << 11) | 20) & 0xFu; }
#define XB_SPIN(cond, bar) do { unsigned _sp = 0; while (cond) { __builtin_amdgcn_s_sleep(1); \
    if ((++_sp & 255u) == 0u) { if (xb_ld(&(bar)[XB_TMO])) break; if (_sp > XB_SPIN_CAP) { atomicAdd(&(bar)[XB_TMO], 1u); break; } } } } while (0)

struct XcdBarrier {
    unsigned* bar; unsigned x;
    volatile LAS unsigned* st;
};

__device__ __forceinline__ XcdBarrier xcd_barrier_post(unsigned* bar, volatile LAS unsigned* st) {
    XcdBarrier b; b.bar = bar; b.x = xb_xcc_id(); b.st = st;
    if (threadIdx.x == 0) (void)xb_add(&bar[XB_XCNT(b.x)], 1u);
    return b;
}
__device__ __forceinline__ void xcd_barrier_complete(unsigned* bar, unsigned x, unsigned& nloc, unsigned& nx) {
    const unsigned G = gridDim.x * gridDim.y * gridDim.z;
    unsigned sum, cnt, mine, sp = 0u;
    for (;;) {
        sum = 0u; cnt = 0u; mine = 0u;
#pragma unroll
        for (unsigned j = 0; j < 16; ++j) { const unsigned c = xb_ld(&bar[XB_XCNT(j)]); sum += c; cnt += (c > 0u) ? 1u : 0u; mine = (j == x) ? c : mine; }
        if (sum == G) break;
        __builtin_amdgcn_s_sleep(1);
        if ((++sp & 255u) == 0u) { if (xb_ld(&bar[XB_TMO])) break; if (sp > XB_SPIN_CAP) { atomicAdd(&bar[XB_TMO], 1u); break; } }
    }
    nloc = mine > 0u ? mine : 1u; nx = cnt > 0u ? cnt : 1u;
}

__device__ __forceinline__ void xcd_barrier(const XcdBarrier& b, bool leader) {
    asm volatile("s_waitcnt vmcnt(0)" ::: "memory");
    __syncthreads();
    if (leader) {
        unsigned* bar = b.bar;
        __builtin_amdgcn_s_waitcnt(0);
        unsigned nloc = b.st[0], nx = b.st[1];
        if (nloc == 0u) { xcd_barrier_complete(bar, b.x, nloc, nx); b.st[0] = nloc; b.st[1] = nx; }
        const unsigned old = xb_add(&bar[XB_XSUB(b.x)], 1u);
        const unsigned gen = old / nloc;
        if (old + 1u == (gen + 1u) * nloc) {
            __builtin_amdgcn_fence(__ATOMIC_RELEASE, "agent");
            asm volatile("s_waitcnt vmcnt(0)" ::: "memory");
            const unsigned og = xb_add(&bar[XB_TOP], 1u);
            const unsigned tg = og / nx;
            if (og + 1u == (tg + 1u) * nx) xb_add(&bar[XB_TOPGEN], 1u);
            else XB_SPIN(xb_ld(&bar[XB_TOPGEN]) == tg, bar);
            __builtin_amdgcn_fence(__ATOMIC_ACQUIRE, "agent");
            xb_add(&bar[XB_XGEN(b.x)], 1u);
            asm volatile("s_waitcnt vmcnt(0)" ::: "memory");
        } else {
            XB_SPIN(xb_ld(&bar[XB_XGEN(b.x)]) == gen, bar);
            __builtin_amdgcn_fence(__ATOMIC_ACQUIRE, "agent");
            asm volatile("s_waitcnt vmcnt(0)" ::: "memory");
        }
    }
    __syncthreads();
}

struct Args { const float* in[21]; float* out; unsigned char* ws; int ph_lo, ph_hi; };
static_assert(sizeof(Args) == 23 * 8 + 8, "Args has no padding");


#if defined(__HIP_DEVICE_COMPILE__)
#define ASSUME_GLOBAL(p_) __builtin_assume(!__builtin_amdgcn_is_shared(p_) && !__builtin_amdgcn_is_private(p_))
#else
#define ASSUME_GLOBAL(p_) ((void)0)
#endif
#define IN_(k) (args.in[k])
#define x_in IN_(0)
#define c_in IN_(1)
#define ctx IN_(2)
#define c_ctx IN_(3)
#define w_ada IN_(4)
#define b_ada IN_(5)
#define norm_pre IN_(6)
#define norm_post IN_(7)
#define w_in IN_(8)
#define b_merge IN_(9)
#define pool_w IN_(10)
#define pool_scale IN_(11)
#define conv_w IN_(12)
#define conv_b IN_(13)
#define dt_bias IN_(14)
#define a_log IN_(15)
#define d_skip IN_(16)
#define ssd_norm IN_(17)
#define w_proj_pool IN_(18)
#define w_proj_ssd IN_(19)
#define w_out IN_(20)
#define out_p (args.out)
#define WSB(off) ((bf16_t*)(ws_l + (off)))
#define WSF(off) ((float*)(ws_l + (off)))
#define WIN WSB(WS_WIN)
#define WPP WSB(WS_WPP)
#define WPS WSB(WS_WPS)
#define WO WSB(WS_WO)
#define PW WSB(WS_PW)
#define MOD WSF(WS_MOD)
#define HC WSB(WS_HC)
#define CXBC WSB(WS_CXBC)
#define CXT WSB(WS_CXT)
#define CBT WSB(WS_CBT)
#define CDT WSF(WS_CDT)
#define CDTV WSF(WS_CDTV)
#define CACS WSF(WS_CACS)
#define HX WSB(WS_HX)
#define V WSB(WS_V)
#define SZS WSB(WS_SZS)
#define GATES WSB(WS_GATES)
#define XBC WSB(WS_XBC)
#define DTR WSF(WS_DTR)
#define DTV WSF(WS_DTV)
#define ACS WSF(WS_ACS)
#define XT WSB(WS_XT)
#define CG WSB(WS_CG)
#define BT WSB(WS_BT)
#define GT WSB(WS_GT)
#define YF WSB(WS_YF)
#define YP WSB(WS_YP)
#define YB WSB(WS_YB)
#define MRG WSB(WS_MRG)
__global__ void __launch_bounds__(NTHR, 2) fwd_megakernel(Args args) {
    extern __shared__ __attribute__((aligned(16))) unsigned char lds_raw[];
    cg::grid_group grid = cg::this_grid();
    LAS unsigned char* lds = (LAS unsigned char*)lds_raw;
#pragma unroll
    for (int k_ = 0; k_ < 21; ++k_) ASSUME_GLOBAL(args.in[k_]);
    ASSUME_GLOBAL(args.out);
    grid.sync();
    { volatile LAS unsigned* st0 = (volatile LAS unsigned*)(lds + LDS_BYTES - 64); if (threadIdx.x < 16) st0[threadIdx.x] = 0u; }
    __syncthreads();
    const XcdBarrier bar = xcd_barrier_post((unsigned*)(GAS unsigned*)(args.ws + WS_BAR), (volatile LAS unsigned*)(lds + LDS_BYTES - 64));
    const int G = gridDim.x, bx = blockIdx.x, NGW = G * 8, wave_k = __builtin_amdgcn_readfirstlane((int)threadIdx.x >> 6);
    const int lo = args.ph_lo, hi = args.ph_hi;
    int ph = 0;
#ifndef PROBE_MASK
#define PROBE_MASK 0
#endif
#define PHASE_BEGIN(id_) if (lo <= ph && ph < hi) { for (int rep_ = 0; rep_ <= ((PROBE_MASK >> (id_)) & 1); ++rep_) { if (rep_) __syncthreads(); int tid_l = wave_k * 64 + fresh_lane(); asm volatile("" : "+v"(tid_l)); const int tid = tid_l, lane = tid & 63, wave = wave_k; \
        int vcu_l = (G % 8 == 0) ? (bx % 8) * (G / 8) + bx / 8 : bx; asm volatile("" : "+s"(vcu_l)); const int vcu = vcu_l, gw = vcu * 8 + wave; (void)tid; (void)lane; (void)gw; \
        unsigned char* ws_l = args.ws; asm volatile("" : "+s"(ws_l)); ASSUME_GLOBAL(ws_l);
#define PHASE_END } } ++ph; if (lo < ph && ph < hi) xcd_barrier(bar, wave_k == 0 && fresh_lane() == 0);

    PHASE_BEGIN(0)
        for (int it = vcu; it < 48; it += G) mod_item(lds, c_in, c_ctx, w_ada, b_ada, MOD, it, tid);
        LAS float* scr = (LAS float*)(lds + wave * 16384);
        constexpr int I_IN = 16 * 290, I_PP = 16 * 32, I_PS = 32 * 32, I_O = 16 * 32, I_PW = 4 * 8;
        for (int it = gw; it < I_IN + I_PP + I_PS + I_O + 4 * I_PW; it += NGW) {
            int r = it;
            if (r < I_IN) { transpose_item(w_in, 1024, 9280, WIN, 1024, 0, scr, r, lane); continue; } r -= I_IN;
            if (r < I_PP) { transpose_item(w_proj_pool, 1024, 1024, WPP, 1024, 0, scr, r, lane); continue; } r -= I_PP;
            if (r < I_PS) { transpose_item(w_proj_ssd, 2048, 1024, WPS, 2048, 0, scr, r, lane); continue; } r -= I_PS;
            if (r < I_O) { transpose_item(w_out, 1024, 1024, WO, 1024, 0, scr, r, lane); continue; } r -= I_O;
            { const int gq = r / I_PW; transpose_item(pool_w + (size_t)gq * 65536, 256, 256, PW, 256, gq * 256, scr, r % I_PW, lane); }
        }
    PHASE_END
    PHASE_BEGIN(1)
        for (int m = gw; m < CT; m += NGW) modnorm_row(ctx + (size_t)m * 1024, norm_pre, MOD + 16 * 3072, HC + (size_t)m * 1024, lane);
        for (int m = gw; m < T; m += NGW) modnorm_row(x_in + (size_t)m * 1024, norm_pre, MOD + (m >> 12) * 3072, HX + (size_t)m * 1024, lane);
    PHASE_END
    for (int grp = 0; grp < NGRP; ++grp) {
        const int b0 = grp * NB; const size_t tok0 = (size_t)b0 * SEQ;
        float* outg = out_p + tok0 * 1024;
        bf16_t* SZP = (bf16_t*)outg; bf16_t* DD = (bf16_t*)outg + (size_t)T * 1024;
        PHASE_BEGIN(2)
            if (grp == 0) {
                pg8::Gemm g{HC, WIN + (size_t)24 * 256 * 1024, 1024, 1024, 1024, 0}; pg8::StaticOrder S; S.init(CT, 13 * 256, G, bx);
                EpiInProj E{nullptr, nullptr, nullptr, nullptr, CXBC, CDT, b_merge, 24};
                pg8::gemm_phase<EpiInProj, pg8::StaticOrder, true, true>(lds, g, S, E, tid);
            }
            { pg8::Gemm g{HX, WIN, 1024, 1024, 1024, 0}; pg8::StaticOrder S; S.init(T, INP, G, bx);
              EpiInProj E{V, SZP, SZS, GATES, XBC, DTR, b_merge, 0};
              pg8::gemm_phase<EpiInProj, pg8::StaticOrder, true, true>(lds, g, S, E, tid); }
        PHASE_END
        PHASE_BEGIN(3)
            if (grp == 0) {
                for (int it = vcu; it < 16 * 2 * 4; it += G) { const int g = it & 3, cc = (it >> 2) & 1, b = it >> 3;
                    conv_bc_item(lds, CXBC + (size_t)b * CTXL * 3072, CTXL, cc, g, CBT + ((size_t)((b * 2 + cc) * 512 + g * 128)) * 128, nullptr, nullptr, conv_w, conv_b, tid); }
                for (int it = vcu; it < 16 * 2; it += G) { const int cc = it & 1, b = it >> 1;
                    dt_item(lds, CDT + (size_t)b * CTXL * 64, CTXL, cc, CDTV + (size_t)b * 32 * CTXL, CACS + (size_t)b * 32 * CTXL, (size_t)16 * 32 * CTXL, dt_bias, a_log, tid); }
            }
            for (int it = vcu; it < NB * 32 * 4; it += G) { const int g = it & 3, cc = (it >> 2) & 31, b = it >> 7;
                conv_bc_item(lds, XBC + (size_t)b * SEQ * 3072, SEQ, cc, g, BT + ((size_t)((b * 32 + cc) * 512 + g * 128)) * 128, CG + ((size_t)(((b * 32 + cc) * 4 + g) * 128)) * 128,
                             GT + ((size_t)(((b * 32 + cc) * 4 + g) * 128)) * 128, conv_w, conv_b, tid); }
            for (int it = vcu; it < NB * 32; it += G) { const int cc = it & 31, b = it >> 5;
                dt_item(lds, DTR + (size_t)b * SEQ * 64, SEQ, cc, DTV + (size_t)b * 32 * SEQ, ACS + (size_t)b * 32 * SEQ, (size_t)NB * 32 * SEQ, dt_bias, a_log, tid); }
            { LAS unsigned char* wl = lds + wave * (64 * RS);
              if (grp == 0) for (int it = gw; it < 16 * 2 * 32; it += NGW) { const int hb = it & 31, cc = (it >> 5) & 1, b = it >> 6;
                    conv_xs_wave(wl, CXBC + (size_t)b * CTXL * 3072, CTXL, cc, hb, CXT + ((size_t)((b * 2 + cc) * 2048 + hb * 64)) * 128, conv_w, conv_b, lane); }
              for (int it = gw; it < NB * 32 * 32; it += NGW) { const int hb = it & 31, cc = (it >> 5) & 31, b = it >> 10;
                    conv_xs_wave(wl, XBC + (size_t)b * SEQ * 3072, SEQ, cc, hb, XT + ((size_t)((b * 32 + cc) * 2048 + hb * 64)) * 128, conv_w, conv_b, lane); }
              for (int it = gw; it < NB * 64 * 16; it += NGW) { const int cq = it & 3, gi = (it >> 2) & 3, r = (it >> 4) & 63, b = it >> 10;
                    pool_wave(wl, V + (size_t)b * SEQ * 1024, DD + (size_t)b * SEQ * 1024, r, gi, cq, lane); } }
        PHASE_END
        PHASE_BEGIN(4)
            ssd_phase(lds, ws_l, d_skip, b0, vcu, G, tid);
        PHASE_END
        PHASE_BEGIN(5)
            for (int it = gw; it < T * 4; it += NGW) { const int gq = it & 3; const size_t m = (size_t)(it >> 2);
                gnorm_item(YF + m * 2048 + gq * 512, YB + m * 2048 + gq * 512, SZS + m * 2048 + gq * 512, ssd_norm + gq * 512, lane); }
            asm volatile("s_waitcnt vmcnt(0)" ::: "memory"); __syncthreads();
            { pg8::Gemm g{DD, PW, 1024, 256, 256, 256}; pg8::StaticOrder S; S.init(T, 1024, G, bx);
              EpiPool E{YP, SZP, pool_scale};
              pg8::gemm_phase<EpiPool, pg8::StaticOrder, true, true>(lds, g, S, E, tid); }
        PHASE_END
        PHASE_BEGIN(6)
            { pg8::Gemm g{YP, WPP, 1024, 1024, 1024, 0}; pg8::StaticOrder S; S.init(T, 1024, G, bx);
              EpiM1 E{outg, GATES};
              pg8::gemm_phase<EpiM1, pg8::StaticOrder, true, true>(lds, g, S, E, tid); }
            asm volatile("s_waitcnt vmcnt(0)" ::: "memory"); __syncthreads();
            { pg8::Gemm g{YF, WPS, 2048, 2048, 2048, 0}; pg8::StaticOrder S; S.init(T, 1024, G, bx);
              EpiM2 E{outg, GATES, MRG};
              pg8::gemm_phase<EpiM2, pg8::StaticOrder, true, true>(lds, g, S, E, tid); }
        PHASE_END
        PHASE_BEGIN(7)
            { pg8::Gemm g{MRG, WO, 1024, 1024, 1024, 0}; pg8::StaticOrder S; S.init(T, 1024, G, bx);
              EpiF32 E{outg};
              pg8::gemm_phase<EpiF32, pg8::StaticOrder, true, true>(lds, g, S, E, tid); }
        PHASE_END
        PHASE_BEGIN(8)
            for (int m = gw; m < T; m += NGW) { const size_t row = tok0 + m; final_row(out_p + row * 1024, x_in + row * 1024, norm_post, MOD + (row >> 12) * 3072 + 2048, lane); }
            if (grp + 1 < NGRP) for (int m = gw; m < T; m += NGW) { const size_t row = tok0 + T + m; modnorm_row(x_in + row * 1024, norm_pre, MOD + (row >> 12) * 3072, HX + (size_t)m * 1024, lane); }
        PHASE_END
    }
#undef PHASE_BEGIN
#undef PHASE_END
}

#undef x_in
#undef c_in
#undef ctx
#undef c_ctx
#undef w_ada
#undef b_ada
#undef norm_pre
#undef norm_post
#undef w_in
#undef b_merge
#undef pool_w
#undef pool_scale
#undef conv_w
#undef conv_b
#undef dt_bias
#undef a_log
#undef d_skip
#undef ssd_norm
#undef w_proj_pool
#undef w_proj_ssd
#undef w_out
#undef out_p
#undef WIN
#undef WPP
#undef WPS
#undef WO
#undef PW
#undef MOD
#undef HC
#undef CXBC
#undef CXT
#undef CBT
#undef CDT
#undef CDTV
#undef CACS
#undef HX
#undef V
#undef SZS
#undef GATES
#undef XBC
#undef DTR
#undef DTV
#undef ACS
#undef XT
#undef CG
#undef BT
#undef GT
#undef YF
#undef YP
#undef YB
#undef MRG
extern "C" void kernel_launch(void* const* d_in, const int* in_sizes, int n_in, void* d_out, int out_size, void* d_ws, size_t ws_size, hipStream_t stream) {
    static int grid = 0;
    if (grid == 0) {
        int dev = 0, cus = 0, per_cu = 0;
        (void)hipGetDevice(&dev); (void)hipDeviceGetAttribute(&cus, hipDeviceAttributeMultiprocessorCount, dev);
        (void)hipFuncSetAttribute((const void*)fwd_megakernel, hipFuncAttributeMaxDynamicSharedMemorySize, LDS_BYTES);
        (void)hipOccupancyMaxActiveBlocksPerMultiprocessor(&per_cu, (const void*)fwd_megakernel, NTHR, LDS_BYTES);
        if (per_cu < 1) per_cu = 1;
        grid = cus * per_cu;
        if (n_in != 21 || ws_size < WS_END) { fprintf(stderr, "kernel_launch: unexpected n_in %d / ws %zu\n", n_in, ws_size); }
        (void)hipGetLastError();
    }
    (void)hipMemsetAsync((char*)d_ws + WS_BAR, 0, 16384, stream);
    Args a{};
    for (int i = 0; i < 21; ++i) a.in[i] = (const float*)d_in[i];
    a.out = (float*)d_out; a.ws = (unsigned char*)d_ws; a.ph_lo = 0; a.ph_hi = 1 << 20;
    void* kargs[] = {&a};
    hipError_t e = hipLaunchCooperativeKernel((const void*)fwd_megakernel, dim3(grid), dim3(NTHR), kargs, LDS_BYTES, stream);
    if (e != hipSuccess) fprintf(stderr, "cooperative launch failed: %s (grid %d)\n", hipGetErrorString(e), grid);
}
```

Measured before the change: 3.524 ms.

## Stage GEMM epilogue and SSD output stores through LDS for row-contiguous writes

Epilogue stores of several GEMM phases and the SSD output now go through a small per-wave LDS patch, so that each lane writes a full 16-byte segment of a contiguous row instead of scattered fragments. The intermediate TMP buffer between the two merge GEMMs is changed from fp32 to bf16, which halves its traffic but lowers its precision. SiLU and softplus are rewritten to use exp2 and log builtins with a small-value polynomial path. These changes add LDS round trips and waits, and they depend on spare LDS space at the chosen offsets.

Result: faster. 3.350 ms (-4.9%).

```diff
diff --git a/kernel.hip b/kernel.hip
--- a/kernel.hip
+++ b/kernel.hip
@@ -200,6 +200,7 @@
 DI float bflo(unsigned w) { return __uint_as_float(w << 16); }
 DI float bfhi(unsigned w) { return __uint_as_float(w & 0xffff0000u); }
 DI float silu_f(float x) { return x * __builtin_amdgcn_rcpf(1.f + __expf(-x)); }
+DI float silu_k(float x, float nk) { return x * __builtin_amdgcn_rcpf(1.f + __builtin_amdgcn_exp2f(x * nk)); }
 DI float sigm_f(float x) { return __builtin_amdgcn_rcpf(1.f + __expf(-x)); }
 DI float wave_sum(float v, int lane) {
 #pragma unroll
@@ -211,9 +212,17 @@
 #define MFMA16(a, b, c) __builtin_amdgcn_mfma_f32_16x16x32_bf16((a), (b), (c), 0, 0, 0)
 
 DI int fresh_lane() { unsigned m = ~0u; asm volatile("" : "+s"(m)); int l = (int)__builtin_amdgcn_mbcnt_hi(m, __builtin_amdgcn_mbcnt_lo(m, 0u)); asm volatile("" : "+v"(l)); return l; }
+constexpr int EPI_PATCH_OFF = 131072, EPI_PATCH_BYTES = 1280;
+DI void wave_store_rows(unsigned patch, int ln, u32x4 w, unsigned char* gbase, size_t row_stride_bytes) {
+    *(LAS u32x4*)(patch + (ln & 15) * 80 + (ln >> 4) * 16) = w;
+    asm volatile("s_waitcnt lgkmcnt(0)" ::: "memory");
+    const u32x4 r = *(const LAS u32x4*)(patch + (ln >> 2) * 80 + (ln & 3) * 16);
+    *(GAS u32x4*)(gbase + (size_t)(ln >> 2) * row_stride_bytes + (ln & 3) * 16) = r;
+    asm volatile("" ::: "memory");
+}
 struct EpiInProj {
     static constexpr bool PERM = true, AFTER_DRAIN = false;
-    bf16_t *V, *SZP, *SZS, *GATES, *XBC; float* DT; const float* b_merge; int pn_base;
+    bf16_t *V, *SZP, *SZS, *GATES, *XBC; float* DT; const float* b_merge; int pn_base; unsigned patch0;
     __device__ __forceinline__ void operator()(const f32x4 (&acc)[2][2][4][2], const pg8::Unit& u, int wr, int wc, int, int) const { const int ln_ = fresh_lane(), fr = ln_ & 15, fq = ln_ >> 4;
         const int pn = u.pn + pn_base; int mode, ldc, colt; bf16_t* O;
         if (pn < 4) { mode = 0; O = V; ldc = 1024; colt = pn * 256; }
@@ -233,12 +242,12 @@
             }
             return;
         }
-        const int col0 = colt + wc * 32 + 8 * fq;
+        const int col0 = colt + wc * 32 + 8 * fq; const unsigned patch = patch0 + (wr * 4 + wc) * EPI_PATCH_BYTES;
 #define INPROJ_WALK(...) \
-        _Pragma("unroll") for (int ai = 0; ai < 2; ++ai) _Pragma("unroll") for (int m = 0; m < 4; ++m) { bf16_t* rowp = O + (size_t)(row0 + ai * 128 + m * 16) * ldc + col0; \
+        _Pragma("unroll") for (int ai = 0; ai < 2; ++ai) _Pragma("unroll") for (int m = 0; m < 4; ++m) { bf16_t* rowu = O + (size_t)(u.pm * 256 + wr * 64 + ai * 128 + m * 16) * ldc + colt + wc * 32; \
             _Pragma("unroll") for (int bj = 0; bj < 2; ++bj) { f32x4 v0 = acc[ai][bj][m][0], v1 = acc[ai][bj][m][1]; __VA_ARGS__ \
                 u32x4 w; w.x = cvt_pk_bf16(v0[0], v0[1]); w.y = cvt_pk_bf16(v0[2], v0[3]); w.z = cvt_pk_bf16(v1[0], v1[1]); w.w = cvt_pk_bf16(v1[2], v1[3]); \
-                *(GAS u32x4*)(rowp + bj * 128) = w; } asm volatile("" ::: "memory"); }
+                wave_store_rows(patch, ln_, w, (unsigned char*)(rowu + bj * 128), (size_t)ldc * 2); } asm volatile("" ::: "memory"); }
         if (mode == 0) { INPROJ_WALK() }
         else if (mode == 1) { INPROJ_WALK(_Pragma("unroll") for (int e = 0; e < 4; ++e) { v0[e] = silu_f(v0[e]); v1[e] = silu_f(v1[e]); }) }
         else { f32x4 bm[2][2];
@@ -253,9 +262,10 @@
     _Pragma("unroll") for (int bj = 0; bj < 2; ++bj) { const int col = col0_ + bj * 128; const f32x4 v0 = acc[ai][bj][m][0], v1 = acc[ai][bj][m][1]; __VA_ARGS__ } asm volatile("" ::: "memory"); }
 
 #define EPI_ROW(g_) ((size_t)(row0_ + ((g_) >> 2) * 128 + ((g_) & 3) * 16))
+#define EPI_ROWU(g_) ((size_t)(u.pm * 256 + wr * 64 + ((g_) >> 2) * 128 + ((g_) & 3) * 16))
 struct EpiPool {
     static constexpr bool PERM = true, AFTER_DRAIN = false;
-    bf16_t* YP; const bf16_t* SZP; const float* pscale;
+    bf16_t* YP; const bf16_t* SZP; const float* pscale; unsigned patch0;
     __device__ __forceinline__ void operator()(const f32x4 (&acc)[2][2][4][2], const pg8::Unit& u, int wr, int wc, int, int) const { const int ln_ = fresh_lane(), fr = ln_ & 15, fq = ln_ >> 4;
         const int row0_ = u.pm * 256 + wr * 64 + fr, col0_ = u.pn * 256 + wc * 32 + 8 * fq;
         f32x4 ps[2][2];
@@ -274,14 +284,14 @@
             for (int bj = 0; bj < 2; ++bj) { const f32x4 v0 = acc[ai][bj][m][0], v1 = acc[ai][bj][m][1]; float z[8]; unpack8(cur[bj], z); float o[8];
 #pragma unroll
                 for (int e = 0; e < 4; ++e) { o[e] = v0[e] * ps[bj][0][e] * z[e]; o[4 + e] = v1[e] * ps[bj][1][e] * z[4 + e]; }
-                *(GAS u32x4*)(YP + EPI_ROW(g) * 1024 + col0_ + bj * 128) = pack8(o); }
+                wave_store_rows(patch0 + (wr * 4 + wc) * EPI_PATCH_BYTES, ln_, pack8(o), (unsigned char*)(YP + EPI_ROWU(g) * 1024 + u.pn * 256 + wc * 32 + bj * 128), 2048); }
 #pragma unroll
             for (int bj = 0; bj < 2; ++bj) cur[bj] = nxt[bj]; }
     }
 };
 struct EpiM1 {
     static constexpr bool PERM = true, AFTER_DRAIN = false;
-    float* TMP; const bf16_t* GATES;
+    bf16_t* TMP; const bf16_t* GATES; unsigned patch0;
     __device__ __forceinline__ void operator()(const f32x4 (&acc)[2][2][4][2], const pg8::Unit& u, int wr, int wc, int, int) const { const int ln_ = fresh_lane(), fr = ln_ & 15, fq = ln_ >> 4;
         const int row0_ = u.pm * 256 + wr * 64 + fr, col0_ = u.pn * 256 + wc * 32 + 8 * fq;
         u32x4 cur[2], nxt[2];
@@ -294,36 +304,35 @@
                 for (int bj = 0; bj < 2; ++bj) nxt[bj] = *(const GAS u32x4*)(GATES + EPI_ROW(g + 1) * 2048 + col0_ + bj * 128); }
             asm volatile("" ::: "memory");
 #pragma unroll
-            for (int bj = 0; bj < 2; ++bj) { const f32x4 v0 = acc[ai][bj][m][0], v1 = acc[ai][bj][m][1]; float gt[8]; unpack8(cur[bj], gt); f32x4 o0, o1;
-#pragma unroll
-                for (int e = 0; e < 4; ++e) { o0[e] = v0[e] * gt[e]; o1[e] = v1[e] * gt[4 + e]; }
-                float* tp = TMP + EPI_ROW(g) * 1024 + col0_ + bj * 128; *(GAS f32x4*)tp = o0; *(GAS f32x4*)(tp + 4) = o1; }
+            for (int bj = 0; bj < 2; ++bj) { const f32x4 v0 = acc[ai][bj][m][0], v1 = acc[ai][bj][m][1]; float gt[8]; unpack8(cur[bj], gt); float o[8];
+#pragma unroll
+                for (int e = 0; e < 4; ++e) { o[e] = v0[e] * gt[e]; o[4 + e] = v1[e] * gt[4 + e]; }
+                wave_store_rows(patch0 + (wr * 4 + wc) * EPI_PATCH_BYTES, ln_, pack8(o), (unsigned char*)(TMP + EPI_ROWU(g) * 1024 + u.pn * 256 + wc * 32 + bj * 128), 2048); }
 #pragma unroll
             for (int bj = 0; bj < 2; ++bj) cur[bj] = nxt[bj]; }
     }
 };
 struct EpiM2 {
     static constexpr bool PERM = true, AFTER_DRAIN = false;
-    const float* TMP; const bf16_t* GATES; bf16_t* MRG;
+    const bf16_t* TMP; const bf16_t* GATES; bf16_t* MRG; unsigned patch0;
     __device__ __forceinline__ void operator()(const f32x4 (&acc)[2][2][4][2], const pg8::Unit& u, int wr, int wc, int, int) const { const int ln_ = fresh_lane(), fr = ln_ & 15, fq = ln_ >> 4;
         const int row0_ = u.pm * 256 + wr * 64 + fr, col0_ = u.pn * 256 + wc * 32 + 8 * fq;
-        u32x4 cg_[2], ng_[2]; f32x4 ct_[2][2], nt_[2][2];
-#pragma unroll
-        for (int bj = 0; bj < 2; ++bj) { cg_[bj] = *(const GAS u32x4*)(GATES + EPI_ROW(0) * 2048 + 1024 + col0_ + bj * 128); const float* tp = TMP + EPI_ROW(0) * 1024 + col0_ + bj * 128; ct_[bj][0] = *(const GAS f32x4*)tp; ct_[bj][1] = *(const GAS f32x4*)(tp + 4);
-            ng_[bj] = cg_[bj]; nt_[bj][0] = ct_[bj][0]; nt_[bj][1] = ct_[bj][1]; }
+        u32x4 cg_[2], ng_[2], ct_[2], nt_[2];
+#pragma unroll
+        for (int bj = 0; bj < 2; ++bj) { cg_[bj] = *(const GAS u32x4*)(GATES + EPI_ROW(0) * 2048 + 1024 + col0_ + bj * 128); ct_[bj] = *(const GAS u32x4*)(TMP + EPI_ROW(0) * 1024 + col0_ + bj * 128); ng_[bj] = cg_[bj]; nt_[bj] = ct_[bj]; }
 #pragma unroll
         for (int g = 0; g < 8; ++g) { const int ai = g >> 2, m = g & 3;
             if (g < 7) {
 #pragma unroll
-                for (int bj = 0; bj < 2; ++bj) { ng_[bj] = *(const GAS u32x4*)(GATES + EPI_ROW(g + 1) * 2048 + 1024 + col0_ + bj * 128); const float* tp = TMP + EPI_ROW(g + 1) * 1024 + col0_ + bj * 128; nt_[bj][0] = *(const GAS f32x4*)tp; nt_[bj][1] = *(const GAS f32x4*)(tp + 4); } }
+                for (int bj = 0; bj < 2; ++bj) { ng_[bj] = *(const GAS u32x4*)(GATES + EPI_ROW(g + 1) * 2048 + 1024 + col0_ + bj * 128); nt_[bj] = *(const GAS u32x4*)(TMP + EPI_ROW(g + 1) * 1024 + col0_ + bj * 128); } }
             asm volatile("" ::: "memory");
 #pragma unroll
-            for (int bj = 0; bj < 2; ++bj) { const f32x4 v0 = acc[ai][bj][m][0], v1 = acc[ai][bj][m][1]; float gt[8]; unpack8(cg_[bj], gt); float o[8];
-#pragma unroll
-                for (int e = 0; e < 4; ++e) { o[e] = ct_[bj][0][e] + v0[e] * gt[e]; o[4 + e] = ct_[bj][1][e] + v1[e] * gt[4 + e]; }
-                *(GAS u32x4*)(MRG + EPI_ROW(g) * 1024 + col0_ + bj * 128) = pack8(o); }
-#pragma unroll
-            for (int bj = 0; bj < 2; ++bj) { cg_[bj] = ng_[bj]; ct_[bj][0] = nt_[bj][0]; ct_[bj][1] = nt_[bj][1]; } }
+            for (int bj = 0; bj < 2; ++bj) { const f32x4 v0 = acc[ai][bj][m][0], v1 = acc[ai][bj][m][1]; float gt[8], tp[8]; unpack8(cg_[bj], gt); unpack8(ct_[bj], tp); float o[8];
+#pragma unroll
+                for (int e = 0; e < 4; ++e) { o[e] = tp[e] + v0[e] * gt[e]; o[4 + e] = tp[4 + e] + v1[e] * gt[4 + e]; }
+                wave_store_rows(patch0 + (wr * 4 + wc) * EPI_PATCH_BYTES, ln_, pack8(o), (unsigned char*)(MRG + EPI_ROWU(g) * 1024 + u.pn * 256 + wc * 32 + bj * 128), 2048); }
+#pragma unroll
+            for (int bj = 0; bj < 2; ++bj) { cg_[bj] = ng_[bj]; ct_[bj] = nt_[bj]; } }
     }
 };
 struct EpiF32 {
@@ -406,6 +415,7 @@
 constexpr int RS = 272;
 DI void conv_xs_wave(LAS unsigned char* wl, const bf16_t* src, int L, int c, int hb, bf16_t* dst_tile, const float* conv_w, const float* conv_b, int lane) {
     const int cp = lane & 31, th = lane >> 5, ch = hb * 64 + 2 * cp;
+    float nk = -1.4426950408889634f; asm volatile("" : "+v"(nk));
     float w0[4], w1[4];
 #pragma unroll
     for (int k = 0; k < 4; ++k) { w0[k] = ((const GAS float*)conv_w)[k * 3072 + ch]; w1[k] = ((const GAS float*)conv_w)[k * 3072 + ch + 1]; }
@@ -420,7 +430,7 @@
         for (int u = 0; u < 8; ++u) { float s0 = b0, s1 = b1;
 #pragma unroll
             for (int k = 0; k < 4; ++k) { s0 += w0[k] * bflo(raw[blk * 8 + u + k]); s1 += w1[k] * bfhi(raw[blk * 8 + u + k]); }
-            o0[u] = silu_f(s0); o1[u] = silu_f(s1); }
+            o0[u] = silu_k(s0, nk); o1[u] = silu_k(s1, nk); }
         *(LAS u32x4*)(wl + (2 * cp) * RS + (th * 64 + blk * 8) * 2) = pack8(o0);
         *(LAS u32x4*)(wl + (2 * cp + 1) * RS + (th * 64 + blk * 8) * 2) = pack8(o1); }
     asm volatile("s_waitcnt lgkmcnt(0)" ::: "memory");
@@ -432,6 +442,7 @@
 DI void conv_bc_item(LAS unsigned char* lds, const bf16_t* src, int L, int c, int g, bf16_t* bt_tile, bf16_t* cg_rows, bf16_t* gt_tile, const float* conv_w, const float* conv_b, int tid) {
     LAS unsigned char* sB = lds; LAS unsigned char* sC = lds + 128 * RS;
     {
+        float nk = -1.4426950408889634f; asm volatile("" : "+v"(nk));
         const int p_ = tid & 127, tq = tid >> 7, mat = p_ >> 6, n2 = 2 * (p_ & 63), ch = 2048 + mat * 512 + g * 128 + n2;
         LAS unsigned char* sM = mat ? sC : sB;
         float w0[4], w1[4];
@@ -449,7 +460,7 @@
             for (int u = 0; u < 8; ++u) { float s0 = b0, s1 = b1;
 #pragma unroll
                 for (int k = 0; k < 4; ++k) { s0 += w0[k] * bflo(raw[ps][u + k]); s1 += w1[k] * bfhi(raw[ps][u + k]); }
-                o0[u] = silu_f(s0); o1[u] = silu_f(s1);
+                o0[u] = silu_k(s0, nk); o1[u] = silu_k(s1, nk);
                 *(LAS unsigned*)(sM + (tk0 + u) * RS + n2 * 2) = cvt_pk_bf16(o0[u], o1[u]); }
             if (mat == 0) { const int cb_ = ((tk0 >> 5) * 64 + ((tk0 >> 3) & 3) * 16) * 16;
                 *(GAS u32x4*)((char*)bt_tile + ((n2 >> 4) * 4096 + cb_ + (n2 & 15) * 16)) = pack8(o0); *(GAS u32x4*)((char*)bt_tile + (((n2 + 1) >> 4) * 4096 + cb_ + ((n2 + 1) & 15) * 16)) = pack8(o1); } }
@@ -479,7 +490,9 @@
     const float bias = ((const GAS float*)dt_bias)[col], A = -__expf(((const GAS float*)a_log)[col]);
     float dtl[16], cs[16];
 #pragma unroll
-    for (int u = 0; u < 16; ++u) { const float x = ((const GAS float*)dtr)[(size_t)(c * 128 + seg * 16 + u) * 64 + col] + bias; dtl[u] = x > 20.f ? x : log1pf(expf(x)); }
+    for (int u = 0; u < 16; ++u) { const float x = ((const GAS float*)dtr)[(size_t)(c * 128 + seg * 16 + u) * 64 + col] + bias; const float e = __builtin_amdgcn_exp2f(x * 1.4426950408889634f);
+        const float sp = e < 0.03125f ? e * (1.f - e * (0.5f - e * (0.33333334f - 0.25f * e))) : 0.6931471805599453f * __builtin_amdgcn_logf(1.f + e);
+        dtl[u] = x > 20.f ? x : sp; }
     float run = 0.f;
     if (dir == 0) {
 #pragma unroll
@@ -541,7 +554,7 @@
 DI void ssd_phase(LAS unsigned char* lds, const unsigned char* ws, const float* d_skip_p, int b0, int vcu, int G, int tid_in) {
     int tid_l = tid_in; asm volatile("" : "+v"(tid_l));
     const int tid = tid_l, wid = __builtin_amdgcn_readfirstlane(tid >> 6), lane = tid & 63, fr = lane & 15, fq = lane >> 4;
-    constexpr int TILE = 64 * RS, OFF_HB = 2 * TILE, OFF_SC = 4 * TILE;
+    constexpr int TILE = 64 * RS, OFF_HB = 2 * TILE, OFF_SC = 4 * TILE, OFF_Y = OFF_SC + 4096;
     const unsigned lb = (unsigned)(size_t)lds;
     unsigned a_frag = lb + fr * RS + fq * 16, a_f = lb + OFF_SC + fq * 32, a_xw = lb + (tid >> 3) * RS + (tid & 7) * 32, a_hw = lb + OFF_HB + fr * RS + wid * 32 + fq * 8,
              a_ai = lb + OFF_SC + 512 + (wid * 16 + fr) * 4, a_sc = lb + OFF_SC;
@@ -549,7 +562,6 @@
     unsigned ln_bt = wid * 4096 + lane * 16, ln_xt = tid * 32;
     asm volatile("" : "+v"(ln_bt), "+v"(ln_xt));
 #define LN_DA() ({ unsigned t_ = ln_xt; asm volatile("" : "+v"(t_)); t_ >> 3; })
-#define LN_Y() ({ unsigned t_ = ln_bt; asm volatile("" : "+v"(t_)); ((t_ >> 12) << 16) | (((t_ >> 4) & 15u) << 12) | (((t_ >> 8) & 3u) << 3); })
 #define XTF(q, pb, ks) (*(const LAS bf16x8*)(a_frag + ((q) * TILE + (pb) * 16 * RS + (ks) * 64)))
 #define HBF(q, pb, ks) (*(const LAS bf16x8*)(a_frag + (OFF_HB + (q) * TILE + (pb) * 16 * RS + (ks) * 64)))
 #define SCV(q, arr, ks, half) (*(const LAS f32x4*)(a_f + ((q) * 2048 + (arr) * 512 + (ks) * 128 + (half) * 16)))
@@ -637,10 +649,15 @@
                     }
                 }
                 unsigned yo = (unsigned)(q == 0 ? WS_YF : WS_YB) + ((unsigned)(bl * 4096 + c_ * 128) * 2048u + h * 64) * 2u; UNI(yo);
-                unsigned char* yrow = (unsigned char*)ws + yo + LN_Y();
-#pragma unroll
-                for (int pb = 0; pb < 4; ++pb) { u32x2 pk; pk.x = cvt_pk_bf16(accD[pb][0], accD[pb][1]); pk.y = cvt_pk_bf16(accD[pb][2], accD[pb][3]);
-                    *(GAS u32x2*)(yrow + pb * 32) = pk; }
+                { unsigned t_ = ln_bt; asm volatile("" : "+v"(t_)); const unsigned ln = (t_ >> 4) & 63u, wv = t_ >> 12;
+                  const unsigned yw = lb + OFF_Y + wv * 2304u + (ln & 15u) * 144u + (ln >> 4) * 8u, yr = lb + OFF_Y + wv * 2304u + (ln >> 3) * 144u + (ln & 7u) * 16u;
+#pragma unroll
+                  for (int pb = 0; pb < 4; ++pb) { u32x2 pk; pk.x = cvt_pk_bf16(accD[pb][0], accD[pb][1]); pk.y = cvt_pk_bf16(accD[pb][2], accD[pb][3]); *(LAS u32x2*)(yw + pb * 32) = pk; }
+                  asm volatile("s_waitcnt lgkmcnt(0)" ::: "memory");
+                  const u32x4 r0 = *(const LAS u32x4*)(yr), r1 = *(const LAS u32x4*)(yr + 8 * 144);
+                  unsigned char* yrow = (unsigned char*)ws + yo + ((wv * 16u + (ln >> 3)) * 4096u + (ln & 7u) * 16u);
+                  *(GAS u32x4*)(yrow) = r0; *(GAS u32x4*)(yrow + 8 * 4096) = r1;
+                  asm volatile("s_waitcnt lgkmcnt(0)" ::: "memory"); }
                 if (s + 1 < 34) SSD_LOAD_GT_CG(q, s + 1);
               }
             } else if (s + 1 >= 2) { SSD_LOAD_GT_CG(0, s + 1); SSD_LOAD_GT_CG(1, s + 1); }
@@ -667,7 +684,6 @@
 #undef SSD_LOAD_GT_CG
 #undef UNI
 #undef LN_DA
-#undef LN_Y
 #undef XTF
 #undef HBF
 #undef SCV
@@ -852,11 +868,11 @@
         PHASE_BEGIN(2)
             if (grp == 0) {
                 pg8::Gemm g{HC, WIN + (size_t)24 * 256 * 1024, 1024, 1024, 1024, 0}; pg8::StaticOrder S; S.init(CT, 13 * 256, G, bx);
-                EpiInProj E{nullptr, nullptr, nullptr, nullptr, CXBC, CDT, b_merge, 24};
+                EpiInProj E{nullptr, nullptr, nullptr, nullptr, CXBC, CDT, b_merge, 24, (unsigned)(size_t)lds + EPI_PATCH_OFF};
                 pg8::gemm_phase<EpiInProj, pg8::StaticOrder, true, true>(lds, g, S, E, tid);
             }
             { pg8::Gemm g{HX, WIN, 1024, 1024, 1024, 0}; pg8::StaticOrder S; S.init(T, INP, G, bx);
-              EpiInProj E{V, SZP, SZS, GATES, XBC, DTR, b_merge, 0};
+              EpiInProj E{V, SZP, SZS, GATES, XBC, DTR, b_merge, 0, (unsigned)(size_t)lds + EPI_PATCH_OFF};
               pg8::gemm_phase<EpiInProj, pg8::StaticOrder, true, true>(lds, g, S, E, tid); }
         PHASE_END
         PHASE_BEGIN(3)
@@ -887,16 +903,16 @@
                 gnorm_item(YF + m * 2048 + gq * 512, YB + m * 2048 + gq * 512, SZS + m * 2048 + gq * 512, ssd_norm + gq * 512, lane); }
             asm volatile("s_waitcnt vmcnt(0)" ::: "memory"); __syncthreads();
             { pg8::Gemm g{DD, PW, 1024, 256, 256, 256}; pg8::StaticOrder S; S.init(T, 1024, G, bx);
-              EpiPool E{YP, SZP, pool_scale};
+              EpiPool E{YP, SZP, pool_scale, (unsigned)(size_t)lds + EPI_PATCH_OFF};
               pg8::gemm_phase<EpiPool, pg8::StaticOrder, true, true>(lds, g, S, E, tid); }
         PHASE_END
         PHASE_BEGIN(6)
             { pg8::Gemm g{YP, WPP, 1024, 1024, 1024, 0}; pg8::StaticOrder S; S.init(T, 1024, G, bx);
-              EpiM1 E{outg, GATES};
+              EpiM1 E{(bf16_t*)outg, GATES, (unsigned)(size_t)lds + EPI_PATCH_OFF};
               pg8::gemm_phase<EpiM1, pg8::StaticOrder, true, true>(lds, g, S, E, tid); }
             asm volatile("s_waitcnt vmcnt(0)" ::: "memory"); __syncthreads();
             { pg8::Gemm g{YF, WPS, 2048, 2048, 2048, 0}; pg8::StaticOrder S; S.init(T, 1024, G, bx);
-              EpiM2 E{outg, GATES, MRG};
+              EpiM2 E{(const bf16_t*)outg, GATES, MRG, (unsigned)(size_t)lds + EPI_PATCH_OFF};
               pg8::gemm_phase<EpiM2, pg8::StaticOrder, true, true>(lds, g, S, E, tid); }
         PHASE_END
         PHASE_BEGIN(7)
```
